# Kernel optimization log

Measured on AMD Instinct MI355X. Metric: run time of the kernel, lower is better.

## Reference

```python
"""Two-layer hybrid diffusion backbone over latent tokens with an un-noised context prefix.

Layer i uses token mixer (i mod 2): 0 = bidirectional mLSTM (xLSTM matrix memory, chunkwise with a
running-max stabiliser), 1 = bidirectional multi-scale retention (RetNet, chunkwise-recurrent).
Every layer is a macaron: half SwiGLU FFN -> token mixer -> half SwiGLU FFN. Each sub-layer is
pre-RMSNorm with adaLN shift/scale/gate from SiLU(cond) through a per-layer linear map
(cond = c for latent tokens, c_ctx for context tokens). Context tokens share all weights, read only
context, and the final context scan state of each direction seeds that direction's latent scan.

Inputs:  x (BATCH, SEQ, D_MODEL), c (BATCH, D_MODEL), ctx (BATCH, CTX_LEN, D_MODEL), c_ctx (D_MODEL,)
Output:  (BATCH, SEQ, D_MODEL) latent stream after the final RMSNorm.
"""
import jax, jax.numpy as jnp
from jax import lax

D_MODEL = 1024
BATCH = 4
SEQ = 8192
DEPTH = 2

GRID_W = 64
CTX_LEN = 256
N_MIXERS = 2
CHUNK = 128
D_FF = 2816
FFN_RES = 0.5
NORM_EPS = 1e-6
N_MOD = 9

M_HEADS = 8
M_DK = D_MODEL // 16
M_DV = D_MODEL // M_HEADS
M_QK = M_HEADS * M_DK
M_V = M_HEADS * M_DV
CONV_W = 5
M_IN = 2 * M_QK + 2 * M_V + 4 * M_HEADS
M_INIT = -1e30

R_HEADS = 4
R_DK = D_MODEL // R_HEADS
R_DV = 2 * R_DK
R_QK = R_HEADS * R_DK
R_V = R_HEADS * R_DV
R_IN = 2 * R_QK + 2 * R_V
ROPE_BASE = 10000.0

N_A = (DEPTH + 1) // 2
N_B = DEPTH // 2


F32 = jnp.float32


def rmsnorm(h, g):
    hf = h.astype(F32)
    y = hf * lax.rsqrt(jnp.mean(hf * hf, axis=-1, keepdims=True) + NORM_EPS)
    return (y * g.astype(F32)).astype(h.dtype)


def modnorm(h, g, mod, j):
    return rmsnorm(h, g) * (1 + mod[:, :, 3 * j + 1]) + mod[:, :, 3 * j]


def swiglu(h, w13, w2):
    a, b = jnp.split(h @ w13, 2, axis=-1)
    return (jax.nn.silu(a) * b) @ w2


def half_ffn(h, mod, g, w13, w2, j):
    return h + FFN_RES * mod[:, :, 3 * j + 2] * swiglu(modnorm(h, g, mod, j), w13, w2)


def to_heads(a, n_heads):
    B, T, _ = a.shape
    return a.reshape(B, T, n_heads, -1).transpose(0, 2, 1, 3)


def head_norm(o):
    mu = jnp.mean(o, axis=-1, keepdims=True)
    var = jnp.mean(jnp.square(o - mu), axis=-1, keepdims=True)
    o = (o - mu) * lax.rsqrt(var + NORM_EPS)
    B, H, T, d = o.shape
    return o.transpose(0, 2, 1, 3).reshape(B, T, H * d)


def to_chunks(a):
    B, H, T = a.shape[:3]
    a = a.reshape(B, H, T // CHUNK, CHUNK, *a.shape[3:])
    return jnp.moveaxis(a, 2, 0)


def from_chunks(a):
    a = jnp.moveaxis(a, 0, 2)
    return a.reshape(a.shape[0], a.shape[1], -1, *a.shape[4:])


def centred_dwconv(a, w):
    C = a.shape[-1]
    return lax.conv_general_dilated(
        a, w[:, None, :].astype(a.dtype), window_strides=(1,),
        padding=[(CONV_W // 2, CONV_W // 2)],
        dimension_numbers=("NWC", "WIO", "NWC"), feature_group_count=C)


def run_bidirectional(scan_fw, scan_bw, ctx_fw, ctx_bw, lat_fw, lat_bw, init):
    """Forward and backward scans; each latent scan starts from its direction's final context state."""
    flip = lambda xs: tuple(jnp.flip(a, axis=2) for a in xs)
    oc_f, st_f = scan_fw(ctx_fw, init)
    ox_f, _ = scan_fw(lat_fw, st_f)
    oc_b, st_b = scan_bw(flip(ctx_bw), init)
    ox_b, _ = scan_bw(flip(lat_bw), st_b)
    return oc_f + jnp.flip(oc_b, axis=2), ox_f + jnp.flip(ox_b, axis=2)


def mlstm_scan(inputs, state):
    """Stabilised chunkwise mLSTM. inputs: q,k (B,H,T,dk), v (B,H,T,dv), i-preact, log f (B,H,T).
    state: (C (B,H,dk,dv), n (B,H,dk), m (B,H)), true memory = C * exp(m)."""
    tri = jnp.tril(jnp.ones((CHUNK, CHUNK), dtype=bool))

    def step(carry, inp):
        C, n, m = carry
        q, k, v, ig, lf = inp
        b = jnp.cumsum(lf, axis=-1)
        a = b + m[..., None]
        d = jnp.where(tri, b[..., :, None] - b[..., None, :] + ig[..., None, :], -jnp.inf)
        m_t = jnp.maximum(a, jnp.max(d, axis=-1))
        w_inter = jnp.exp(a - m_t)
        s = jnp.einsum("bhtd,bhsd->bhts", q, k) * jnp.exp(d - m_t[..., None])
        num = w_inter[..., None] * jnp.einsum("bhtd,bhde->bhte", q, C) + jnp.einsum("bhts,bhse->bhte", s, v)
        den = w_inter * jnp.einsum("bhtd,bhd->bht", q, n) + jnp.sum(s, axis=-1)
        h = num / jnp.maximum(jnp.abs(den), jnp.exp(-m_t))[..., None]
        g_prev = b[..., -1] + m
        g_s = b[..., -1:] - b + ig
        m_new = jnp.maximum(g_prev, jnp.max(g_s, axis=-1))
        w_prev = jnp.exp(g_prev - m_new)
        w_s = jnp.exp(g_s - m_new[..., None])
        C = w_prev[..., None, None] * C + jnp.einsum("bhs,bhsd,bhse->bhde", w_s, k, v)
        n = w_prev[..., None] * n + jnp.einsum("bhs,bhsd->bhd", w_s, k)
        return (C, n, m_new), h

    state, h = lax.scan(step, state, tuple(to_chunks(a) for a in inputs))
    return from_chunks(h), state


def retention_scan(inputs, R, lg):
    """Chunkwise-recurrent retention. inputs: q,k (B,H,T,dk), v (B,H,T,dv); R (B,H,dk,dv); lg (H,) log decay."""
    pos = jnp.arange(CHUNK, dtype=F32)
    diff = pos[:, None] - pos[None, :]
    dec = jnp.exp(jnp.where(diff >= 0, diff[None] * lg[:, None, None], -jnp.inf))
    xi = jnp.exp((pos[None] + 1.0) * lg[:, None])
    zeta = jnp.exp((CHUNK - 1.0 - pos)[None] * lg[:, None])
    g_chunk = jnp.exp(CHUNK * lg)

    def step(R, inp):
        q, k, v = inp
        s = jnp.einsum("bhtd,bhsd->bhts", q, k) * dec
        o = jnp.einsum("bhts,bhse->bhte", s, v) + jnp.einsum("bhtd,bhde->bhte", q, R) * xi[..., None]
        R = g_chunk[:, None, None] * R + jnp.einsum("bhsd,bhse->bhde", k * zeta[..., None], v)
        return R, o

    R, o = lax.scan(step, R, tuple(to_chunks(a) for a in inputs))
    return from_chunks(o), R


def axial_rope(a, rows):
    """2D rotary on latent tokens: first half of the rotation pairs by row, second half by column."""
    n_pairs = a.shape[-1] // 2
    n_f = n_pairs // 2
    inv = jnp.power(ROPE_BASE, -jnp.arange(n_f, dtype=F32) / n_f)
    row = jnp.broadcast_to(jnp.arange(rows, dtype=F32)[:, None], (rows, GRID_W)).reshape(-1)
    col = jnp.broadcast_to(jnp.arange(GRID_W, dtype=F32)[None, :], (rows, GRID_W)).reshape(-1)
    ang = jnp.concatenate([row[:, None] * inv, col[:, None] * inv], axis=-1)
    cos, sin = jnp.cos(ang), jnp.sin(ang)
    ap = a.reshape(*a.shape[:-1], n_pairs, 2)
    ae, ao = ap[..., 0], ap[..., 1]
    return jnp.stack([ae * cos - ao * sin, ae * sin + ao * cos], axis=-1).reshape(a.shape)


def mlstm_mixer(hc, hx, w_in, gate_b, conv_w, norm_g, w_out, with_ctx_out):
    def project(h):
        B, T, _ = h.shape
        u = h @ w_in
        qk, v, o, gates = jnp.split(u, [2 * M_QK, 2 * M_QK + M_V, 2 * M_QK + 2 * M_V], axis=-1)
        qk = jax.nn.silu(centred_dwconv(qk, conv_w))
        q, k = jnp.split(qk, 2, axis=-1)
        q = to_heads(q, M_HEADS).astype(F32)
        k = to_heads(k, M_HEADS).astype(F32) * (M_DK ** -0.5)
        v = to_heads(v, M_HEADS).astype(F32)
        g = (gates + gate_b).astype(F32).reshape(B, T, 4, M_HEADS).transpose(2, 0, 3, 1)
        fw = (q, k, v, g[0], jax.nn.log_sigmoid(g[1]))
        bw = (q, k, v, g[2], jax.nn.log_sigmoid(g[3]))
        return fw, bw, o

    c_fw, c_bw, oc = project(hc)
    x_fw, x_bw, ox = project(hx)
    B = hx.shape[0]
    init = (jnp.zeros((B, M_HEADS, M_DK, M_DV), F32), jnp.zeros((B, M_HEADS, M_DK), F32),
            jnp.full((B, M_HEADS), M_INIT, F32))
    hc_sum, hx_sum = run_bidirectional(mlstm_scan, mlstm_scan, c_fw, c_bw, x_fw, x_bw, init)

    def out(hs, o, ref):
        y = head_norm(hs) * norm_g.astype(F32) * jax.nn.sigmoid(o.astype(F32))
        return y.astype(ref.dtype) @ w_out

    yx = out(hx_sum, ox, hx)
    yc = out(hc_sum, oc, hc) if with_ctx_out else None
    return yx, yc


def retention_mixer(hc, hx, rows, w_in, decay_logit, norm_g, w_out, with_ctx_out):
    def project(h, rope):
        u = h @ w_in
        q, k, v, g = jnp.split(u, [R_QK, 2 * R_QK, 2 * R_QK + R_V], axis=-1)
        q = to_heads(q, R_HEADS).astype(F32)
        k = to_heads(k, R_HEADS).astype(F32) * (R_DK ** -0.5)
        v = to_heads(v, R_HEADS).astype(F32)
        if rope:
            q, k = axial_rope(q, rows), axial_rope(k, rows)
        return (q, k, v), g

    lg = jax.nn.log_sigmoid(decay_logit.astype(F32))
    c_in, gc = project(hc, False)
    x_in, gx = project(hx, True)
    B = hx.shape[0]
    init = jnp.zeros((B, R_HEADS, R_DK, R_DV), F32)
    scan_fw = lambda inp, st: retention_scan(inp, st, lg[0])
    scan_bw = lambda inp, st: retention_scan(inp, st, lg[1])
    oc_sum, ox_sum = run_bidirectional(scan_fw, scan_bw, c_in, c_in, x_in, x_in, init)

    def out(o, g, ref):
        y = head_norm(o) * norm_g.astype(F32) * jax.nn.silu(g.astype(F32))
        return y.astype(ref.dtype) @ w_out

    yx = out(ox_sum, gx, hx)
    yc = out(oc_sum, gc, hc) if with_ctx_out else None
    return yx, yc


def setup_inputs(seed: int = 0) -> dict:
    key = jax.random.key(seed)
    ks = jax.random.split(key, 20)
    nrm = lambda k, shape, s: jax.random.normal(k, shape, F32) * s
    x = nrm(ks[0], (BATCH, SEQ, D_MODEL), 1.0)
    c = nrm(ks[1], (BATCH, D_MODEL), 1.0)
    ctx = nrm(ks[2], (BATCH, CTX_LEN, D_MODEL), 1.0)
    c_ctx = nrm(ks[3], (D_MODEL,), 1.0)
    mod_w = nrm(ks[4], (DEPTH, D_MODEL, N_MOD * D_MODEL), 0.5 * D_MODEL ** -0.5)
    mod_b = nrm(ks[5], (DEPTH, N_MOD * D_MODEL), 0.01)
    norm_g = 1.0 + nrm(ks[6], (DEPTH, 3, D_MODEL), 0.01)
    ffn_w13 = nrm(ks[7], (DEPTH, 2, D_MODEL, 2 * D_FF), D_MODEL ** -0.5)
    ffn_w2 = nrm(ks[8], (DEPTH, 2, D_FF, D_MODEL), D_FF ** -0.5)
    m_w_in = nrm(ks[9], (N_A, D_MODEL, M_IN), D_MODEL ** -0.5)
    f_bias = jnp.linspace(3.0, 6.0, M_HEADS, dtype=F32)
    zero_h = jnp.zeros((M_HEADS,), F32)
    m_gate_b = jnp.concatenate([zero_h, f_bias, zero_h, f_bias]) + nrm(ks[10], (N_A, 4 * M_HEADS), 0.1)
    m_conv_w = nrm(ks[11], (N_A, CONV_W, 2 * M_QK), CONV_W ** -0.5)
    m_norm_g = 1.0 + nrm(ks[12], (N_A, M_V), 0.01)
    m_w_out = nrm(ks[13], (N_A, M_V, D_MODEL), M_V ** -0.5)
    r_w_in = nrm(ks[14], (N_B, D_MODEL, R_IN), D_MODEL ** -0.5)
    decay0 = jnp.log(jnp.exp2(5.0 + jnp.arange(R_HEADS, dtype=F32)) - 1.0)
    r_decay = decay0 + nrm(ks[15], (N_B, 2, R_HEADS), 0.05)
    r_norm_g = 1.0 + nrm(ks[16], (N_B, R_V), 0.01)
    r_w_out = nrm(ks[17], (N_B, R_V, D_MODEL), R_V ** -0.5)
    final_g = 1.0 + nrm(ks[18], (D_MODEL,), 0.01)
    return {"x": x, "c": c, "ctx": ctx, "c_ctx": c_ctx, "mod_w": mod_w, "mod_b": mod_b,
            "norm_g": norm_g, "ffn_w13": ffn_w13, "ffn_w2": ffn_w2, "m_w_in": m_w_in,
            "m_gate_b": m_gate_b, "m_conv_w": m_conv_w, "m_norm_g": m_norm_g, "m_w_out": m_w_out,
            "r_w_in": r_w_in, "r_decay": r_decay, "r_norm_g": r_norm_g, "r_w_out": r_w_out,
            "final_g": final_g}


def reference(x, c, ctx, c_ctx, mod_w, mod_b, norm_g, ffn_w13, ffn_w2, m_w_in, m_gate_b, m_conv_w,
              m_norm_g, m_w_out, r_w_in, r_decay, r_norm_g, r_w_out, final_g):
    B, T, D = x.shape
    rows = T // GRID_W
    sc = jax.nn.silu(c)
    scc = jax.nn.silu(c_ctx)
    for i in range(DEPTH):
        mod_x = (sc @ mod_w[i] + mod_b[i]).reshape(B, 1, N_MOD, D)
        mod_c = (scc @ mod_w[i] + mod_b[i]).reshape(1, 1, N_MOD, D)
        last = i == DEPTH - 1
        j = i // N_MIXERS
        x = half_ffn(x, mod_x, norm_g[i, 0], ffn_w13[i, 0], ffn_w2[i, 0], 0)
        ctx = half_ffn(ctx, mod_c, norm_g[i, 0], ffn_w13[i, 0], ffn_w2[i, 0], 0)
        hx = modnorm(x, norm_g[i, 1], mod_x, 1)
        hc = modnorm(ctx, norm_g[i, 1], mod_c, 1)
        if i % N_MIXERS == 0:
            yx, yc = mlstm_mixer(hc, hx, m_w_in[j], m_gate_b[j], m_conv_w[j], m_norm_g[j], m_w_out[j], not last)
        else:
            yx, yc = retention_mixer(hc, hx, rows, r_w_in[j], r_decay[j], r_norm_g[j], r_w_out[j], not last)
        x = x + mod_x[:, :, 5] * yx
        x = half_ffn(x, mod_x, norm_g[i, 2], ffn_w13[i, 1], ffn_w2[i, 1], 2)
        if not last:
            ctx = ctx + mod_c[:, :, 5] * yc
            ctx = half_ffn(ctx, mod_c, norm_g[i, 2], ffn_w13[i, 1], ffn_w2[i, 1], 2)
    return rmsnorm(x, final_g)
```

## Files before the change

### kernel.hip

```cpp
#include <hip/hip_runtime.h>
#include <hip/hip_cooperative_groups.h>
#include <cstdio>
#include <cstring>
namespace cg = cooperative_groups;

typedef unsigned short u16;
typedef short bf16x8 __attribute__((ext_vector_type(8)));
typedef short s16x4 __attribute__((ext_vector_type(4)));
typedef float f32x4 __attribute__((ext_vector_type(4)));
typedef unsigned u32x4 __attribute__((ext_vector_type(4)));
typedef unsigned u32x2 __attribute__((ext_vector_type(2)));
#define LAS __attribute__((address_space(3)))
typedef LAS unsigned char* ldsp;

#define NT 33792
#define NL 32768
#define LDS_BYTES 155648

enum { PH_INIT = 0, PH_NORM, PH_GEMM, PH_MCONV, PH_MA, PH_MB, PH_MC, PH_RA, PH_RB, PH_RC, PH_FINAL, PH_NOP };
enum { EPI_SWIGLU = 0, EPI_RESID, EPI_MLSTM_U, EPI_RET_U, EPI_GATE };

struct Phase { int type, M, N, K; int i0, i1; float f0; int pad; const void* A; const void* B; void* O; const void* X; };
#define MAXPH 56
#ifndef SPLITF
#define SPLITF 1
#endif
#define NSPL (SPLITF ? 11 : 0)
#ifndef DUP_TYPES
#define DUP_TYPES 0u
#endif
#ifndef DUP_EPIS
#define DUP_EPIS 0u
#endif
struct Ctx {
  const float *x, *c, *ctx, *c_ctx, *mod_w, *mod_b, *norm_g, *w13, *w2, *m_w_in, *m_gate_b, *m_conv_w, *m_norm_g, *m_w_out, *r_w_in, *r_decay, *r_norm_g, *r_w_out, *final_g;
  float* out; float* modv; float* rope; float* gates; float* mst_n; float* mst_s; float* xr;
  u16* hb; u16* wb; u16* big; u16* y; unsigned* bar; float* part; float* part2;
};
struct Params { Ctx c; int nph; int pad; Phase ph[MAXPH]; };

typedef __bf16 bf16x2_t __attribute__((ext_vector_type(2)));
__device__ __forceinline__ u16 f2bf(float f) { return __builtin_bit_cast(u16, (__bf16)f); }
__device__ __forceinline__ float bf2f(u16 b) { return __uint_as_float(((unsigned)b) << 16); }
__device__ __forceinline__ unsigned pack2(float a, float b) { bf16x2_t v; v[0] = (__bf16)a; v[1] = (__bf16)b; return __builtin_bit_cast(unsigned, v); }
__device__ __forceinline__ float lo2f(unsigned w) { return __uint_as_float(w << 16); }
__device__ __forceinline__ float hi2f(unsigned w) { return __uint_as_float(w & 0xffff0000u); }
__device__ __forceinline__ float4 ldnt4(const float4* p) { const f32x4 v = __builtin_nontemporal_load((const f32x4*)p); return make_float4(v[0], v[1], v[2], v[3]); }
__device__ __forceinline__ void stnt4(float4* p, float4 v) { f32x4 t; t[0] = v.x; t[1] = v.y; t[2] = v.z; t[3] = v.w; __builtin_nontemporal_store(t, (f32x4*)p); }
__device__ __forceinline__ float siluf(float a) { return a * __builtin_amdgcn_rcpf(1.f + __expf(-a)); }
__device__ __forceinline__ float sigmf(float a) { return __builtin_amdgcn_rcpf(1.f + __expf(-a)); }
__device__ __forceinline__ float logsig(float a) { return fminf(a, 0.f) - log1pf(expf(-fabsf(a))); }

__device__ __forceinline__ bf16x8 frag_row(ldsp base, int pitch, int idx0, int k0, int lane) {
  return *(const LAS bf16x8*)(base + (idx0 + (lane & 15)) * pitch + (k0 + 8 * (lane >> 4)) * 2);
}
__device__ __forceinline__ bf16x8 frag_tr(ldsp base, int pitch, int idx0, int k0, int lane) {
  const int g = lane >> 4, li = lane & 15, q = li >> 2, p = li & 3;
  ldsp a = base + (k0 + 8 * g + q) * pitch + (idx0 + 4 * p) * 2;
  s16x4 lo = __builtin_amdgcn_ds_read_tr16_b64_v4i16((LAS s16x4*)a);
  s16x4 hi = __builtin_amdgcn_ds_read_tr16_b64_v4i16((LAS s16x4*)(a + 4 * pitch));
  bf16x8 r; r[0] = lo[0]; r[1] = lo[1]; r[2] = lo[2]; r[3] = lo[3]; r[4] = hi[0]; r[5] = hi[1]; r[6] = hi[2]; r[7] = hi[3]; return r;
}
#define LDS_BAR() do { asm volatile("s_waitcnt lgkmcnt(0)" ::: "memory"); __builtin_amdgcn_s_barrier(); asm volatile("" ::: "memory"); } while (0)
#define SWEEP(NT, DEPTH, FRAG, A, ACC) do { bf16x8 bq_[DEPTH]; \
    _Pragma("unroll") for (int n_ = 0; n_ < DEPTH; ++n_) bq_[n_] = FRAG(n_); __builtin_amdgcn_sched_barrier(0); \
    _Pragma("unroll") for (int n_ = 0; n_ < NT; ++n_) { const bf16x8 cur_ = bq_[n_ % DEPTH]; if (n_ + DEPTH < NT) bq_[n_ % DEPTH] = FRAG(n_ + DEPTH); ACC[n_] = MFMA16(A, cur_, ACC[n_]); __builtin_amdgcn_sched_barrier(0); } } while (0)
#define MFMA16(a, b, c) __builtin_amdgcn_mfma_f32_16x16x32_bf16((a), (b), (c), 0, 0, 0)
__device__ __forceinline__ float shx(float v, int m, int lane) { return __int_as_float(__builtin_amdgcn_ds_bpermute((lane ^ m) << 2, __float_as_int(v))); }
__device__ __forceinline__ float shup(float v, int d, int lane, float ident) { const int src = lane - d; const float r = __int_as_float(__builtin_amdgcn_ds_bpermute(src << 2, __float_as_int(v))); return src >= 0 ? r : ident; }
__device__ __forceinline__ float shdn(float v, int d, int lane, float ident) { const int src = lane + d; const float r = __int_as_float(__builtin_amdgcn_ds_bpermute(src << 2, __float_as_int(v))); return src < 64 ? r : ident; }
__device__ __forceinline__ float lane63(float v) { return __int_as_float(__builtin_amdgcn_readlane(__float_as_int(v), 63)); }
__device__ __forceinline__ float red16l(float v, int lane) { v += shx(v, 1, lane); v += shx(v, 2, lane); v += shx(v, 4, lane); v += shx(v, 8, lane); return v; }

namespace pg8 {
constexpr int BM = 256, BK = 64, HALF = 128, HTB = HALF * BK * 2, NXCD = 8, WGM = 8;
__device__ __forceinline__ int lds_byte(int r, int c) { const int st = (r >> 4) * 2 + (c >> 5), rr = r & 15, cc = c & 31, ob = rr * 64 + cc * 2; return st * 1024 + (ob ^ (((ob >> 9) & 1) << 5)); }
__device__ __forceinline__ void stage_rc(int b, int& R, int& C) { const int st = b / 1024, sb = b % 1024, swz = sb ^ (((sb >> 9) & 1) << 5); R = (st >> 1) * 16 + swz / 64; C = (st & 1) * 32 + (swz % 64) / 2; }
struct Unit { int pm, pn, k0, nt, at; };
struct StaticOrder {
  int nM, nN, nwg, G, c, nsplit, nsu, ntf;
  __device__ void init(int M, int N, int K, int split, int G_, int c_) { nM = M / BM; nN = N / BM; nsplit = 0; nsu = 0; ntf = K / BK;
    if (split) { nM = NL / BM; nsplit = K / 256; nsu = (M / BM - nM) * nN * nsplit; }
    nwg = nM * nN; G = G_; c = c_; }
  __device__ bool next(int i, Unit& u) const {
    const long L = (long)i * G + c;
    int pm = 0, pn = 0, k0 = 0, nt = ntf, at = 0; bool ok = true;
    if (L >= nwg) {
      const long s = L - nwg;
      if (s >= nsu) ok = false;
      else { const int ks = (int)(s % nsplit), r = (int)(s / nsplit); pn = r % nN; pm = nM + r / nN; k0 = ks * 256; nt = 4; at = ks + 1; }
    } else {
      int wgid = (int)L; { const int q = nwg / NXCD, r = nwg % NXCD, xcd = wgid % NXCD, off = wgid / NXCD; wgid = (xcd < r ? xcd * (q + 1) : r * (q + 1) + (xcd - r) * q) + off; }
      const int nig = WGM * nN, gid = wgid / nig, fm = gid * WGM, gsz = (nM - fm) < WGM ? (nM - fm) : WGM;
      pm = fm + ((wgid % nig) % gsz); pn = (wgid % nig) / gsz;
    }
    u.pm = pm; u.pn = pn; u.k0 = k0; u.nt = nt; u.at = at; return ok;
  }
};
}

__device__ __forceinline__ int perm32(int rho) { const int n = rho >> 4, i = rho & 15; return 8 * (i >> 2) + 4 * n + (i & 3); }
__device__ __forceinline__ void epi_apply(const Phase& ph, const Ctx& c, const f32x4 (&acc)[2][2][4][2], int pm, int pn, int at, int wr, int wc, int fr, int fq) {
  const int row0 = pm * 256 + wr * 64 + fr;
  const int epi = ph.i0;
  if (epi == EPI_SWIGLU) {
    u16* O = (u16*)ph.O;
    const int hc = pn * 128 + wc * 32 + fq * 8;
#pragma unroll
    for (int ai = 0; ai < 2; ++ai)
#pragma unroll
      for (int m = 0; m < 4; ++m) {
        const size_t row = row0 + ai * 128 + m * 16;
        const f32x4 a0 = acc[ai][0][m][0], b0 = acc[ai][1][m][0], a1 = acc[ai][0][m][1], b1 = acc[ai][1][m][1];
        u32x4 o; o.x = pack2(siluf(a0[0]) * b0[0], siluf(a0[1]) * b0[1]); o.y = pack2(siluf(a0[2]) * b0[2], siluf(a0[3]) * b0[3]);
        o.z = pack2(siluf(a1[0]) * b1[0], siluf(a1[1]) * b1[1]); o.w = pack2(siluf(a1[2]) * b1[2], siluf(a1[3]) * b1[3]);
        *(u32x4*)(O + row * 2816 + hc) = o;
      }
  } else if (epi == EPI_RESID) {
    float* X = (float*)ph.O; const float* gate = (const float*)ph.X; const float f0 = ph.f0;
    const int r256 = pm * 256; const int set = r256 < NL ? (r256 >> 13) : 4;
    const float* Xs = ((ph.i1 & 2) && r256 < NL) ? c.x : (const float*)X;
    gate += (size_t)set * 9216;
    if (at) {
      float* P = ((ph.i1 & 4) ? c.part2 : c.part) + ((size_t)(at - 1) * 1024 - NL) * 1024;
#pragma unroll
      for (int bj = 0; bj < 2; ++bj)
#pragma unroll
        for (int n = 0; n < 2; ++n) {
          const int col = pn * 256 + bj * 128 + wc * 32 + n * 16 + fq * 4;
#pragma unroll
          for (int ai = 0; ai < 2; ++ai)
#pragma unroll
            for (int m = 0; m < 4; ++m) { const size_t row = row0 + ai * 128 + m * 16; *(f32x4*)(P + row * 1024 + col) = acc[ai][bj][m][n]; }
        }
    } else {
#pragma unroll
      for (int bj = 0; bj < 2; ++bj)
#pragma unroll
        for (int n = 0; n < 2; ++n) {
          const int col = pn * 256 + bj * 128 + wc * 32 + n * 16 + fq * 4;
          const f32x4 g = *(const f32x4*)(gate + col);
#pragma unroll
          for (int ai = 0; ai < 2; ++ai)
#pragma unroll
            for (int m = 0; m < 4; ++m) {
              const size_t row = row0 + ai * 128 + m * 16;
              f32x4 xv = *(const f32x4*)(Xs + row * 1024 + col); const f32x4 a = acc[ai][bj][m][n];
              xv[0] += f0 * g[0] * a[0]; xv[1] += f0 * g[1] * a[1]; xv[2] += f0 * g[2] * a[2]; xv[3] += f0 * g[3] * a[3];
              *(f32x4*)(X + row * 1024 + col) = xv;
            }
        }
    }
  } else if (epi == EPI_MLSTM_U) {
    if (pn < 12) {
      u16* O = (u16*)ph.O;
#pragma unroll
      for (int ai = 0; ai < 2; ++ai)
#pragma unroll
        for (int m = 0; m < 4; ++m) {
          const size_t row = row0 + ai * 128 + m * 16;
#pragma unroll
          for (int bj = 0; bj < 2; ++bj) {
            const int col = pn * 256 + bj * 128 + wc * 32 + fq * 8; const f32x4 a0 = acc[ai][bj][m][0], a1 = acc[ai][bj][m][1];
            u32x4 o; o.x = pack2(a0[0], a0[1]); o.y = pack2(a0[2], a0[3]); o.z = pack2(a1[0], a1[1]); o.w = pack2(a1[2], a1[3]);
            *(u32x4*)(O + row * 3072 + col) = o;
          }
        }
    } else if (wc == 0) {
      float* G = c.gates; const float* gb = c.m_gate_b;
#pragma unroll
      for (int n = 0; n < 2; ++n) {
        const int col = fq * 8 + n * 4; const f32x4 b = *(const f32x4*)(gb + col);
#pragma unroll
        for (int ai = 0; ai < 2; ++ai)
#pragma unroll
          for (int m = 0; m < 4; ++m) {
            const size_t row = row0 + ai * 128 + m * 16; const f32x4 a = acc[ai][0][m][n];
            f32x4 o; o[0] = a[0] + b[0]; o[1] = a[1] + b[1]; o[2] = a[2] + b[2]; o[3] = a[3] + b[3];
            *(f32x4*)(G + row * 32 + col) = o;
          }
      }
    }
  } else if (epi == EPI_RET_U) {
    u16* O = (u16*)ph.O; const float* rope = c.rope;
    const bool dorope = (pn < 4) && (pm * 256 < NL);
#pragma unroll
    for (int ai = 0; ai < 2; ++ai)
#pragma unroll
      for (int m = 0; m < 4; ++m) {
        const size_t row = row0 + ai * 128 + m * 16; const int t = (int)(row & 8191);
#pragma unroll
        for (int bj = 0; bj < 2; ++bj) {
          const int col = pn * 256 + bj * 128 + wc * 32 + fq * 8; f32x4 a0 = acc[ai][bj][m][0], a1 = acc[ai][bj][m][1];
          if (dorope) {
            const int p0 = (col & 255) >> 1;
            const f32x4 c0 = *(const f32x4*)(rope + ((size_t)t * 128 + p0) * 2), c1 = *(const f32x4*)(rope + ((size_t)t * 128 + p0) * 2 + 4);
            const float e0 = a0[0] * c0[0] - a0[1] * c0[1], o0 = a0[0] * c0[1] + a0[1] * c0[0];
            const float e1 = a0[2] * c0[2] - a0[3] * c0[3], o1 = a0[2] * c0[3] + a0[3] * c0[2];
            const float e2 = a1[0] * c1[0] - a1[1] * c1[1], o2 = a1[0] * c1[1] + a1[1] * c1[0];
            const float e3 = a1[2] * c1[2] - a1[3] * c1[3], o3 = a1[2] * c1[3] + a1[3] * c1[2];
            a0[0] = e0; a0[1] = o0; a0[2] = e1; a0[3] = o1; a1[0] = e2; a1[1] = o2; a1[2] = e3; a1[3] = o3;
          }
          u32x4 o; o.x = pack2(a0[0], a0[1]); o.y = pack2(a0[2], a0[3]); o.z = pack2(a1[0], a1[1]); o.w = pack2(a1[2], a1[3]);
          *(u32x4*)(O + row * 2048 + col) = o;
        }
      }
  } else {
    u16* O = (u16*)ph.O;
#pragma unroll
    for (int ai = 0; ai < 2; ++ai)
#pragma unroll
      for (int m = 0; m < 4; ++m) {
        const size_t row = row0 + ai * 128 + m * 16;
#pragma unroll
        for (int bj = 0; bj < 2; ++bj) {
          const int col = pn * 256 + bj * 128 + wc * 32 + fq * 8; const f32x4 a0 = acc[ai][bj][m][0], a1 = acc[ai][bj][m][1];
          u32x4* yp = (u32x4*)(O + row * 2048 + col); u32x4 yv = *yp;
          yv.x = pack2(lo2f(yv.x) * siluf(a0[0]), hi2f(yv.x) * siluf(a0[1])); yv.y = pack2(lo2f(yv.y) * siluf(a0[2]), hi2f(yv.y) * siluf(a0[3]));
          yv.z = pack2(lo2f(yv.z) * siluf(a1[0]), hi2f(yv.z) * siluf(a1[1])); yv.w = pack2(lo2f(yv.w) * siluf(a1[2]), hi2f(yv.w) * siluf(a1[3]));
          *yp = yv;
        }
      }
  }
}

__device__ __forceinline__ void gemm_phase(ldsp lds, const Phase& ph, const Ctx& c) {
  using namespace pg8;
  int tid = threadIdx.x; asm volatile("" : "+v"(tid)); const int wid = __builtin_amdgcn_readfirstlane(tid >> 6), lane = tid & 63, wr = wid >> 2, wc = wid & 3, fr = lane & 15, fq = lane >> 4;
  const int K = ph.K;
  StaticOrder S; S.init(ph.M, ph.N, ph.K, ph.i1 & 1, gridDim.x, blockIdx.x);
  unsigned voffA[2];
#pragma unroll
  for (int i = 0; i < 2; ++i) { int R, C; stage_rc(tid * 16 + i * 8192, R, C); voffA[i] = (unsigned)(R * K + C) * 2u; }
  const size_t kstep = (size_t)(BK * 2);
  const size_t hstep = (size_t)HALF * K * 2;
  const size_t tstep = 2 * hstep;
  const unsigned ldsw = (unsigned)wid * 1024u;
  const int aoff = lds_byte(wr * 64 + fr, fq * 8), boff = lds_byte(wc * 32 + fr, fq * 8);
#define PG8_SA(b, h) (((b) * 2 + (h)) * HTB)
#define PG8_SB(b, h) ((4 + (b) * 2 + (h)) * HTB)
#define PG8_STAGE(bufoff, gbase, voff) do { _Pragma("unroll") for (int _i = 0; _i < 2; ++_i) \
    __builtin_amdgcn_global_load_lds((const unsigned*)((const char*)(gbase) + (voff)[_i]), (LAS unsigned*)(lds + (bufoff) + ldsw + _i * 8192), 16, 0, 0); } while (0)
#define PG8_LDA(dst, b, h) do { _Pragma("unroll") for (int m = 0; m < 4; ++m) _Pragma("unroll") for (int k = 0; k < 2; ++k) dst[m][k] = *(const LAS bf16x8*)(lds + PG8_SA(b, h) + aoff + m * 2048 + k * 1024); } while (0)
#define PG8_LDB(dst, b, h) do { _Pragma("unroll") for (int n = 0; n < 2; ++n) _Pragma("unroll") for (int k = 0; k < 2; ++k) dst[n][k] = *(const LAS bf16x8*)(lds + PG8_SB(b, h) + boff + n * 2048 + k * 1024); } while (0)
#define PG8_MMA(ai, bj, At, Bt) do { __builtin_amdgcn_s_setprio(1); _Pragma("unroll") for (int m = 0; m < 4; ++m) _Pragma("unroll") for (int n = 0; n < 2; ++n) _Pragma("unroll") for (int k = 0; k < 2; ++k) \
    acc[ai][bj][m][n] = __builtin_amdgcn_mfma_f32_16x16x32_bf16(Bt[n][k], At[m][k], acc[ai][bj][m][n], 0, 0, 0); __builtin_amdgcn_s_setprio(0); } while (0)
#define PG8_WAIT_V(n) asm volatile("s_waitcnt vmcnt(" #n ")" ::: "memory")
#define PG8_WAIT_L(n) asm volatile("s_waitcnt lgkmcnt(" #n ")" ::: "memory")
#define PG8_BAR __builtin_amdgcn_s_barrier()
#define PG8_SCHED __builtin_amdgcn_sched_barrier(0)
  Unit cur, nxt; int ui = 0;
  if (!S.next(0, cur)) return;
  f32x4 acc[2][2][4][2];
#pragma unroll
  for (int a = 0; a < 2; ++a)
#pragma unroll
    for (int b = 0; b < 2; ++b)
#pragma unroll
      for (int m = 0; m < 4; ++m)
#pragma unroll
        for (int n = 0; n < 2; ++n) acc[a][b][m][n] = (f32x4){0.f, 0.f, 0.f, 0.f};
  bf16x8 At[4][2], B0[2][2], B1[2][2];
  const char* cA = (const char*)ph.A + (size_t)cur.pm * tstep + (size_t)cur.k0 * 2; const char* cB = (const char*)ph.B + (size_t)cur.pn * tstep + (size_t)cur.k0 * 2;
  PG8_STAGE(PG8_SB(0, 0), cB, voffA); PG8_STAGE(PG8_SA(0, 0), cA, voffA); PG8_STAGE(PG8_SB(0, 1), cB + hstep, voffA); PG8_STAGE(PG8_SA(0, 1), cA + hstep, voffA);
  if (wr == 1) PG8_BAR;
  PG8_WAIT_V(4); PG8_BAR;
  PG8_STAGE(PG8_SB(1, 0), cB + kstep, voffA); PG8_STAGE(PG8_SA(1, 0), cA + kstep, voffA); PG8_STAGE(PG8_SB(1, 1), cB + hstep + kstep, voffA);
  PG8_WAIT_V(6); PG8_BAR;
  for (;;) {
    const bool has_next = S.next(ui + 1, nxt);
    const char* nA = has_next ? (const char*)ph.A + (size_t)nxt.pm * tstep + (size_t)nxt.k0 * 2 : cA; const char* nB = has_next ? (const char*)ph.B + (size_t)nxt.pn * tstep + (size_t)nxt.k0 * 2 : cB;
    const int nt = cur.nt;
    for (int t = 0; t < nt; t += 2) {
      const bool last = (t == nt - 2);
      const char* a1 = cA + (size_t)(t + 1) * kstep;
      const char* a2 = last ? nA : cA + (size_t)(t + 2) * kstep; const char* b2 = last ? nB : cB + (size_t)(t + 2) * kstep;
      const char* a3 = a2 + kstep; const char* b3 = b2 + kstep;
      PG8_LDB(B0, 0, 0); PG8_SCHED; PG8_LDA(At, 0, 0); PG8_STAGE(PG8_SA(1, 1), a1 + hstep, voffA);
      PG8_WAIT_L(8); PG8_BAR; PG8_WAIT_L(0); PG8_MMA(0, 0, At, B0); PG8_BAR; PG8_SCHED;
      PG8_LDB(B1, 0, 1); PG8_STAGE(PG8_SB(0, 0), b2, voffA);
      PG8_BAR; PG8_WAIT_L(0); PG8_MMA(0, 1, At, B1); PG8_BAR;
      PG8_LDA(At, 0, 1); PG8_STAGE(PG8_SA(0, 0), a2, voffA);
      PG8_BAR; PG8_WAIT_L(0); PG8_MMA(1, 0, At, B0); PG8_BAR; PG8_SCHED;
      PG8_STAGE(PG8_SB(0, 1), b2 + hstep, voffA);
      PG8_WAIT_V(6); PG8_BAR; PG8_MMA(1, 1, At, B1); PG8_BAR;
      PG8_LDB(B0, 1, 0); PG8_SCHED; PG8_LDA(At, 1, 0); PG8_STAGE(PG8_SA(0, 1), a2 + hstep, voffA);
      PG8_WAIT_L(8); PG8_BAR; PG8_WAIT_L(0); PG8_MMA(0, 0, At, B0); PG8_BAR; PG8_SCHED;
      PG8_LDB(B1, 1, 1); PG8_STAGE(PG8_SB(1, 0), b3, voffA);
      PG8_BAR; PG8_WAIT_L(0); PG8_MMA(0, 1, At, B1); PG8_BAR;
      PG8_LDA(At, 1, 1); PG8_STAGE(PG8_SA(1, 0), a3, voffA);
      PG8_BAR; PG8_WAIT_L(0); PG8_MMA(1, 0, At, B0); PG8_BAR; PG8_SCHED;
      PG8_STAGE(PG8_SB(1, 1), b3 + hstep, voffA);
      PG8_WAIT_V(6); PG8_BAR; PG8_MMA(1, 1, At, B1); PG8_BAR;
    }
    epi_apply(ph, c, acc, cur.pm, cur.pn, cur.at, wr, wc, fr, fq);
    if (!has_next) break;
#pragma unroll
    for (int a = 0; a < 2; ++a)
#pragma unroll
      for (int b = 0; b < 2; ++b)
#pragma unroll
        for (int m = 0; m < 4; ++m)
#pragma unroll
          for (int n = 0; n < 2; ++n) acc[a][b][m][n] = (f32x4){0.f, 0.f, 0.f, 0.f};
    cur = nxt; cA = nA; cB = nB; ++ui;
  }
  PG8_WAIT_V(0);
  if (wr == 0) PG8_BAR;
  PG8_BAR;
}

__device__ void phase_init(ldsp lds, const Ctx& c) {
  int tid = threadIdx.x; asm volatile("" : "+v"(tid)); const int wid = tid >> 6, lane = tid & 63;
  LAS float* sc = (LAS float*)lds;
  LAS float* red = (LAS float*)(lds + 20480);
  for (int i = tid; i < 5120; i += 512) { const int s = i >> 10, k = i & 1023; const float v = s < 4 ? c.c[s * 1024 + k] : c.c_ctx[k]; sc[i] = siluf(v); }
  __syncthreads();
  for (int item = blockIdx.x; item < 288; item += gridDim.x) {
    const int l = item / 144, j0 = (item % 144) * 64;
    const float* w = c.mod_w + (size_t)l * 1024 * 9216 + j0 + lane;
    float a0 = 0, a1 = 0, a2 = 0, a3 = 0, a4 = 0;
    for (int k = wid * 128; k < wid * 128 + 128; ++k) {
      const float wv = w[(size_t)k * 9216];
      a0 += sc[k] * wv; a1 += sc[1024 + k] * wv; a2 += sc[2048 + k] * wv; a3 += sc[3072 + k] * wv; a4 += sc[4096 + k] * wv;
    }
    red[(wid * 5 + 0) * 64 + lane] = a0; red[(wid * 5 + 1) * 64 + lane] = a1; red[(wid * 5 + 2) * 64 + lane] = a2; red[(wid * 5 + 3) * 64 + lane] = a3; red[(wid * 5 + 4) * 64 + lane] = a4;
    __syncthreads();
    if (tid < 320) { const int s = tid >> 6; float v = 0; for (int ww = 0; ww < 8; ++ww) v += red[(ww * 5 + s) * 64 + lane];
      c.modv[(size_t)(l * 5 + s) * 9216 + j0 + lane] = v + c.mod_b[l * 9216 + j0 + lane]; }
    __syncthreads();
  }
  const size_t gt = (size_t)blockIdx.x * 512 + tid, gs = (size_t)gridDim.x * 512;
  for (size_t i = gt; i < (size_t)8192 * 128; i += gs) {
    const int t = (int)(i >> 7), p = (int)(i & 127); const int f = p & 63; const int pos = p < 64 ? (t >> 6) : (t & 63);
    const double inv = (double)exp2f(-(float)f * 0.20762050593046015f);
    const double rev = (double)pos * inv * 0.15915494309189535; const float fr = (float)(rev - rint(rev));
    c.rope[i * 2] = __builtin_amdgcn_cosf(fr); c.rope[i * 2 + 1] = __builtin_amdgcn_sinf(fr);
  }
  const float4* cs = (const float4*)c.ctx; float4* xd = (float4*)c.xr;
  for (size_t i = gt; i < (size_t)(NT - NL) * 256; i += gs) xd[(size_t)NL * 256 + i] = cs[i];
}

struct TileD { const float* src; u16* dst; int ld, nvalid, sc0, K, n0, k0, perm; float scale; };
__device__ __forceinline__ void tile_desc(const Ctx& c, int kind, int l, int f, int it, TileD& d) {
  const float* src; u16* dst; int ld, nvalid, sc0, K, n0, k0, perm = 1; float scale = 1.f;
  if (kind == 0) {
    if (it < 1408) { const int nb = it >> 4, kb = it & 15; const int pn = nb >> 2, q = nb & 3;
      src = c.w13 + (size_t)(l * 2 + f) * 1024 * 5632; dst = c.wb; ld = 5632; nvalid = 5632; sc0 = (q < 2 ? 0 : 2816) + 128 * pn + (q & 1) * 64; K = 1024; n0 = nb * 64; k0 = kb * 64; }
    else { const int i2 = it - 1408; const int nb = i2 / 44, kb = i2 % 44;
      perm = 0; src = c.w2 + (size_t)(l * 2 + f) * 2816 * 1024; dst = c.wb + (size_t)5632 * 1024; ld = 1024; nvalid = 1024; sc0 = nb * 64; K = 2816; n0 = nb * 64; k0 = kb * 64; }
  } else if (kind == 1) {
    if (it < 832) { const int nb = it >> 4, kb = it & 15; src = c.m_w_in; dst = c.wb; ld = 3104; nvalid = 3104; sc0 = nb * 64; K = 1024; n0 = nb * 64; k0 = kb * 64; }
    else { const int i2 = it - 832; const int nb = i2 >> 4, kb = i2 & 15; perm = 0; src = c.m_w_out; dst = c.wb + (size_t)3328 * 1024; ld = 1024; nvalid = 1024; sc0 = nb * 64; K = 1024; n0 = nb * 64; k0 = kb * 64; }
  } else {
    if (it < 1536) { const int nb = it >> 4, kb = it & 15; const int n = nb * 64; int s0;
      if (n < 4096) { const int hp = n >> 11, r = n & 2047; if (r < 512) s0 = hp * 512 + r; else if (r < 1024) { s0 = 1024 + hp * 512 + (r - 512); scale = 0.0625f; } else s0 = 2048 + hp * 1024 + (r - 1024); }
      else s0 = n;
      src = c.r_w_in; dst = c.wb; ld = 6144; nvalid = 6144; sc0 = s0; K = 1024; n0 = n; k0 = kb * 64; }
    else { const int i2 = it - 1536; const int nb = i2 >> 5, kb = i2 & 31; perm = 0; src = c.r_w_out; dst = c.wb + (size_t)6144 * 1024; ld = 1024; nvalid = 1024; sc0 = nb * 64; K = 2048; n0 = nb * 64; k0 = kb * 64; }
  }
  d.src = src; d.dst = dst; d.ld = ld; d.nvalid = nvalid; d.sc0 = sc0; d.K = K; d.n0 = n0; d.k0 = k0; d.perm = perm; d.scale = scale;
}
__device__ __forceinline__ void tile_load(const TileD& d, int tid, float4& v0, float4& v1) {
  const int kk = tid >> 4, c4 = (tid & 15) * 4; const int col = d.sc0 + c4;
  v0 = make_float4(0.f, 0.f, 0.f, 0.f); v1 = v0;
  if (col < d.nvalid) { const float* p = d.src + (size_t)(d.k0 + kk) * d.ld + col; v0 = *(const float4*)p; v1 = *(const float4*)(p + (size_t)32 * d.ld); }
}

__device__ void phase_norm(ldsp lds, const Phase& ph, const Ctx& c) {
  int tid = threadIdx.x; asm volatile("" : "+v"(tid)); const int wid = tid >> 6, lane = tid & 63;
  const int l = ph.i0, j = ph.i1, kind = ph.pad;
  {
    const int ntile = kind == 0 ? 2112 : (kind == 1 ? 1088 : 2048);
    LAS float* tile = (LAS float*)lds;
    TileD d; float4 p0, p1; int it = blockIdx.x;
    if (it < ntile) { tile_desc(c, kind, l, ph.K, it, d); tile_load(d, tid, p0, p1); }
#pragma unroll 1
    for (; it < ntile; it += gridDim.x) {
      const float sc = d.scale; const int dperm = d.perm; u16* dptr = d.dst + (size_t)(d.n0 + (tid >> 3)) * d.K + d.k0 + (tid & 7) * 8;
      { const int kk = tid >> 4, c4 = (tid & 15) * 4;
        tile[kk * 65 + c4] = p0.x * sc; tile[kk * 65 + c4 + 1] = p0.y * sc; tile[kk * 65 + c4 + 2] = p0.z * sc; tile[kk * 65 + c4 + 3] = p0.w * sc;
        tile[(kk + 32) * 65 + c4] = p1.x * sc; tile[(kk + 32) * 65 + c4 + 1] = p1.y * sc; tile[(kk + 32) * 65 + c4 + 2] = p1.z * sc; tile[(kk + 32) * 65 + c4 + 3] = p1.w * sc; }
      if (it + (int)gridDim.x < ntile) { tile_desc(c, kind, l, ph.K, it + gridDim.x, d); tile_load(d, tid, p0, p1); }
      __syncthreads();
      { const int nd = tid >> 3, kc = (tid & 7) * 8; const int n = dperm ? (nd & 32) + perm32(nd & 31) : nd; u32x4 o;
        o.x = pack2(tile[(kc + 0) * 65 + n], tile[(kc + 1) * 65 + n]); o.y = pack2(tile[(kc + 2) * 65 + n], tile[(kc + 3) * 65 + n]);
        o.z = pack2(tile[(kc + 4) * 65 + n], tile[(kc + 5) * 65 + n]); o.w = pack2(tile[(kc + 6) * 65 + n], tile[(kc + 7) * 65 + n]);
        *(u32x4*)dptr = o; }
      __syncthreads();
    }
  }
  const float* g = c.norm_g + (size_t)(l * 3 + j) * 1024;
  const int nsplit = ph.N >> 8; const float* pbase = (ph.N & 2) ? c.part2 : c.part;
  const int rstride = gridDim.x * 8;
  float4 nv[4];
  { const int row = blockIdx.x * 8 + wid;
    if (row < ph.M) { const float4* xp = (const float4*)((((ph.N & 1) && row < NL) ? c.x : c.xr) + (size_t)row * 1024);
#pragma unroll
      for (int i = 0; i < 4; ++i) nv[i] = ldnt4(xp + lane + 64 * i); } }
  for (int row = blockIdx.x * 8 + wid; row < ph.M; row += rstride) {
    float4 v[4]; float ss = 0.f;
#pragma unroll
    for (int i = 0; i < 4; ++i) v[i] = nv[i];
    { const int nrow = row + rstride;
      if (nrow < ph.M) { const float4* xp = (const float4*)((((ph.N & 1) && nrow < NL) ? c.x : c.xr) + (size_t)nrow * 1024);
#pragma unroll
        for (int i = 0; i < 4; ++i) nv[i] = ldnt4(xp + lane + 64 * i); } }
    if (nsplit > 0 && row >= NL) {
      const float4* gp = (const float4*)((const float*)ph.X + (size_t)4 * 9216);
#pragma unroll
      for (int i = 0; i < 4; ++i) { float4 a = make_float4(0.f, 0.f, 0.f, 0.f);
        for (int ks = 0; ks < nsplit; ++ks) { const float4 pv = ((const float4*)(pbase + ((size_t)ks * 1024 + (row - NL)) * 1024))[lane + 64 * i]; a.x += pv.x; a.y += pv.y; a.z += pv.z; a.w += pv.w; }
        const float4 g4 = gp[lane + 64 * i]; const float f0 = ph.f0;
        v[i].x += f0 * g4.x * a.x; v[i].y += f0 * g4.y * a.y; v[i].z += f0 * g4.z * a.z; v[i].w += f0 * g4.w * a.w;
        ((float4*)(c.xr + (size_t)row * 1024))[lane + 64 * i] = v[i]; }
    }
#pragma unroll
    for (int i = 0; i < 4; ++i) ss += v[i].x * v[i].x + v[i].y * v[i].y + v[i].z * v[i].z + v[i].w * v[i].w;
#pragma unroll
    for (int o = 1; o < 64; o <<= 1) ss += shx(ss, o, lane);
    const float rstd = rsqrtf(ss * (1.f / 1024.f) + 1e-6f);
    const int set = row < NL ? (row >> 13) : 4;
    const float* sh = c.modv + (size_t)(l * 5 + set) * 9216 + (3 * j) * 1024; const float* sc = sh + 1024;
#pragma unroll
    for (int i = 0; i < 4; ++i) {
      const int q = lane + 64 * i; const float4 g4 = ((const float4*)g)[q], s4 = ((const float4*)sh)[q], c4 = ((const float4*)sc)[q];
      u32x2 o; o.x = pack2(v[i].x * rstd * g4.x * (1.f + c4.x) + s4.x, v[i].y * rstd * g4.y * (1.f + c4.y) + s4.y);
      o.y = pack2(v[i].z * rstd * g4.z * (1.f + c4.z) + s4.z, v[i].w * rstd * g4.w * (1.f + c4.w) + s4.w);
      *(u32x2*)(c.hb + (size_t)row * 1024 + q * 4) = o;
    }
  }
}

__device__ void phase_final(const Ctx& c) {
  int tid = threadIdx.x; asm volatile("" : "+v"(tid)); const int wid = tid >> 6, lane = tid & 63;
  for (int row = blockIdx.x * 8 + wid; row < NL; row += gridDim.x * 8) {
    const float4* xp = (const float4*)(c.xr + (size_t)row * 1024);
    float4 v[4]; float ss = 0.f;
#pragma unroll
    for (int i = 0; i < 4; ++i) { v[i] = ldnt4(xp + lane + 64 * i); ss += v[i].x * v[i].x + v[i].y * v[i].y + v[i].z * v[i].z + v[i].w * v[i].w; }
#pragma unroll
    for (int o = 1; o < 64; o <<= 1) ss += shx(ss, o, lane);
    const float rstd = rsqrtf(ss * (1.f / 1024.f) + 1e-6f);
#pragma unroll
    for (int i = 0; i < 4; ++i) { const int q = lane + 64 * i; const float4 g4 = ((const float4*)c.final_g)[q];
      float4 o; o.x = v[i].x * rstd * g4.x; o.y = v[i].y * rstd * g4.y; o.z = v[i].z * rstd * g4.z; o.w = v[i].w * rstd * g4.w;
      stnt4((float4*)(c.out + (size_t)row * 1024) + q, o); }
  }
}

#define MPRE_ELEMS ((size_t)NT * 3072)
__device__ __forceinline__ int m_chunk_row0(int b, int dir, int cs) {
  if (cs < 2) { const int j = dir ? 1 - cs : cs; return NL + b * 256 + j * 128; }
  const int j = dir ? 65 - cs : cs - 2; return b * 8192 + j * 128;
}

__device__ void phase_mconv(const Ctx& c) {
  const u16* pre = c.big; const float* cw = c.m_conv_w;
  int tid = threadIdx.x; asm volatile("" : "+v"(tid)); const size_t gt = (size_t)blockIdx.x * 512 + tid, gs = (size_t)gridDim.x * 512;
  for (size_t i = gt; i < (size_t)NT * 128; i += gs) {
    const int r = (int)(i >> 7), cg = (int)(i & 127) * 8;
    int pos, len; if (r < NL) { pos = r & 8191; len = 8192; } else { pos = (r - NL) & 255; len = 256; }
    float a[8];
#pragma unroll
    for (int q = 0; q < 8; ++q) a[q] = 0.f;
#pragma unroll
    for (int j = 0; j < 5; ++j) {
      const int pp = pos + j - 2;
      if (pp >= 0 && pp < len) {
        const u32x4 u = *(const u32x4*)(pre + (size_t)(r + j - 2) * 3072 + cg);
        const float4 w0 = *(const float4*)(cw + j * 1024 + cg), w1 = *(const float4*)(cw + j * 1024 + cg + 4);
        a[0] += w0.x * lo2f(u.x); a[1] += w0.y * hi2f(u.x); a[2] += w0.z * lo2f(u.y); a[3] += w0.w * hi2f(u.y);
        a[4] += w1.x * lo2f(u.z); a[5] += w1.y * hi2f(u.z); a[6] += w1.z * lo2f(u.w); a[7] += w1.w * hi2f(u.w);
      }
    }
    const float sc = cg >= 512 ? 0.125f : 1.f;
    u32x4 o; o.x = pack2(siluf(a[0]) * sc, siluf(a[1]) * sc); o.y = pack2(siluf(a[2]) * sc, siluf(a[3]) * sc);
    o.z = pack2(siluf(a[4]) * sc, siluf(a[5]) * sc); o.w = pack2(siluf(a[6]) * sc, siluf(a[7]) * sc);
    *(u32x4*)(c.hb + (size_t)r * 1024 + cg) = o;
  }
}

__device__ void phase_ma(ldsp lds, const Ctx& c) {
  int tid = threadIdx.x; asm volatile("" : "+v"(tid)); const int wid = tid >> 6, lane = tid & 63;
  ldsp sK = lds; ldsp sV = lds + 128 * 144; LAS float* sf = (LAS float*)(lds + 128 * 144 + 128 * 272);
  const u16* pre = c.big; u16* mc = c.big + MPRE_ELEMS;
  for (int item = blockIdx.x; item < 2 * 4 * 8 * 65; item += gridDim.x) {
    const int cs = item % 65; const int sq = item / 65; const int h = sq & 7, b = (sq >> 3) & 3, dir = sq >> 5;
    const int row0 = m_chunk_row0(b, dir, cs);
    if (wid == 0) {
      const float* gp = c.gates + (size_t)(row0 + 2 * lane) * 32 + dir * 16 + h;
      const float ig0 = gp[0], lf0 = logsig(gp[8]), ig1 = gp[32], lf1 = logsig(gp[40]);
      const float s2 = lf0 + lf1; float inc = s2;
#pragma unroll
      for (int d = 1; d < 64; d <<= 1) inc += shup(inc, d, lane, 0.f);
      const float total = lane63(inc); const float ex = inc - s2;
      const float g0 = (dir ? ex : total - ex - lf0) + ig0;
      const float g1 = (dir ? ex + lf0 : total - ex - lf0 - lf1) + ig1;
      float mx = fmaxf(g0, g1);
#pragma unroll
      for (int m = 1; m < 64; m <<= 1) mx = fmaxf(mx, shx(mx, m, lane));
      sf[256 + 2 * lane] = __expf(g0 - mx); sf[257 + 2 * lane] = __expf(g1 - mx);
      if (lane == 0) { c.mst_s[4224 + sq * 66 + cs] = total; c.mst_s[sq * 66 + cs] = mx; }
    }
    __syncthreads();
    { const int row = tid >> 2, part = tid & 3; const float w = sf[256 + row];
      const u16* kp = c.hb + (size_t)(row0 + row) * 1024 + 512 + h * 64 + part * 16;
#pragma unroll
      for (int q = 0; q < 2; ++q) { const u32x4 u = *(const u32x4*)(kp + q * 8); u32x4 o;
        o.x = pack2(lo2f(u.x) * w, hi2f(u.x) * w); o.y = pack2(lo2f(u.y) * w, hi2f(u.y) * w); o.z = pack2(lo2f(u.z) * w, hi2f(u.z) * w); o.w = pack2(lo2f(u.w) * w, hi2f(u.w) * w);
        *(LAS u32x4*)(sK + row * 144 + part * 32 + q * 16) = o; }
      const u16* vp = pre + (size_t)(row0 + row) * 3072 + 1024 + h * 128 + part * 32;
#pragma unroll
      for (int q = 0; q < 4; ++q) *(LAS u32x4*)(sV + row * 272 + part * 64 + q * 16) = *(const u32x4*)(vp + q * 8);
    }
    __syncthreads();
    f32x4 acc[4];
#pragma unroll
    for (int n = 0; n < 4; ++n) acc[n] = (f32x4){0.f, 0.f, 0.f, 0.f};
#pragma unroll
    for (int k0 = 0; k0 < 128; k0 += 32) {
      const bf16x8 a = frag_tr(sV, 272, wid * 16, k0, lane);
#pragma unroll
      for (int n = 0; n < 4; ++n) { const bf16x8 bb = frag_tr(sK, 144, n * 16, k0, lane); acc[n] = MFMA16(a, bb, acc[n]); }
    }
    u16* dst = mc + (size_t)(sq * 66 + cs) * 8192;
#pragma unroll
    for (int n = 0; n < 4; ++n)
#pragma unroll
      for (int r = 0; r < 4; ++r) dst[(wid * 16 + 4 * (lane >> 4) + r) * 64 + n * 16 + (lane & 15)] = f2bf(acc[n][r]);
    { float s = 0.f;
#pragma unroll
      for (int p = 0; p < 16; ++p) s += bf2f(*(LAS u16*)(sK + (wid * 16 + p) * 144 + lane * 2));
      sf[384 + wid * 64 + lane] = s; }
    __syncthreads();
    if (tid < 64) { float s = 0.f;
#pragma unroll
      for (int w8 = 0; w8 < 8; ++w8) s += sf[384 + w8 * 64 + tid];
      c.mst_n[(size_t)(sq * 66 + cs) * 64 + tid] = s; }
    __syncthreads();
  }
}

__device__ void phase_mb(const Ctx& c) {
  int tid = threadIdx.x; asm volatile("" : "+v"(tid));
  u16* mc = c.big + MPRE_ELEMS;
  for (int item = blockIdx.x; item < 64 * 8; item += gridDim.x) {
    const int sq = item >> 3, slab = item & 7;
    unsigned* p = (unsigned*)(mc + (size_t)sq * 66 * 8192 + slab * 1024 + tid * 2);
    const bool nth = (slab == 0 && tid < 64);
    float* np = c.mst_n + (size_t)sq * 66 * 64 + tid;
    float m = -1e30f, c0 = 0.f, c1 = 0.f, cn = 0.f;
#pragma unroll 1
    for (int cb = 0; cb < 66; cb += 11) {
      unsigned loc[11]; float nl[11], bl[11], ml[11];
#pragma unroll
      for (int q = 0; q < 11; ++q) { const int cs = cb + q; loc[q] = 0u; nl[q] = 0.f; bl[q] = 0.f; ml[q] = 0.f;
        if (cs < 65) { loc[q] = p[(size_t)cs * 4096]; bl[q] = c.mst_s[4224 + sq * 66 + cs]; ml[q] = c.mst_s[sq * 66 + cs]; if (nth) nl[q] = np[cs * 64]; } }
#pragma unroll
      for (int q = 0; q < 11; ++q) { const int cs = cb + q;
        p[(size_t)cs * 4096] = pack2(c0, c1);
        if (nth) np[cs * 64] = cn;
        if (slab == 0 && tid == 0) c.mst_s[8448 + sq * 66 + cs] = m;
        if (cs < 65) {
          const float mn = fmaxf(bl[q] + m, ml[q]); const float wp = __expf(bl[q] + m - mn), wl = __expf(ml[q] - mn);
          c0 = wp * c0 + wl * lo2f(loc[q]); c1 = wp * c1 + wl * hi2f(loc[q]); cn = wp * cn + wl * nl[q]; m = mn;
        } }
    }
  }
}

__device__ void phase_mc(ldsp lds, const Ctx& c) {
  int tid = threadIdx.x; asm volatile("" : "+v"(tid)); const int wid = tid >> 6, lane = tid & 63;
  ldsp sQ = lds, sK = lds + 18432, sV = lds + 36864, sP = lds + 71680, sC0 = lds + 106496, sC1 = lds + 124928;
  LAS float* sf = (LAS float*)(lds + 143360);
  const u16* pre = c.big; const u16* mc = c.big + MPRE_ELEMS;
  for (int item = blockIdx.x; item < 4 * 8 * 66; item += gridDim.x) {
    const int j = item % 66; const int bh = item / 66; const int h = bh & 7, b = bh >> 3;
    const int row0 = j < 2 ? NL + b * 256 + j * 128 : b * 8192 + (j - 2) * 128;
    const int csf = j, csb = j < 2 ? 1 - j : 67 - j;
    const int sqf = b * 8 + h, sqb = 32 + b * 8 + h;
    const int d2 = tid >> 7, po = tid & 127;
    if (wid < 2) {
      const int dd = wid;
      const float* gp = c.gates + (size_t)(row0 + 2 * lane) * 32 + dd * 16 + h;
      const float ig0 = gp[0], lf0 = logsig(gp[8]), ig1 = gp[32], lf1 = logsig(gp[40]);
      const float s2 = lf0 + lf1; float inc = s2;
#pragma unroll
      for (int d = 1; d < 64; d <<= 1) inc += shup(inc, d, lane, 0.f);
      const float total = lane63(inc); const float ex = inc - s2;
      const float bb0 = dd ? total - ex : ex + lf0;
      const float bb1 = dd ? total - ex - lf0 : ex + s2;
      const float e0 = ig0 - bb0, e1 = ig1 - bb1, e01 = fmaxf(e0, e1);
      const float mpre = c.mst_s[8448 + (dd ? sqb * 66 + csb : sqf * 66 + csf)];
      float pm0, pm1;
      if (!dd) { float P = e01;
#pragma unroll
        for (int d = 1; d < 64; d <<= 1) P = fmaxf(P, shup(P, d, lane, -3.0e38f));
        const float xp = shup(P, 1, lane, -3.0e38f); pm0 = fmaxf(xp, e0); pm1 = fmaxf(xp, e01); }
      else { float S = e01;
#pragma unroll
        for (int d = 1; d < 64; d <<= 1) S = fmaxf(S, shdn(S, d, lane, -3.0e38f));
        const float xs = shdn(S, 1, lane, -3.0e38f); pm1 = fmaxf(xs, e1); pm0 = fmaxf(xs, e01); }
      const float M0 = fmaxf(mpre, pm0), M1 = fmaxf(mpre, pm1);
      const int o = dd * 128 + 2 * lane;
      sf[768 + o] = bb0; sf[769 + o] = bb1; sf[256 + o] = e0; sf[257 + o] = e1; sf[512 + o] = M0; sf[513 + o] = M1;
      sf[1024 + o] = __expf(mpre - M0); sf[1025 + o] = __expf(mpre - M1);
    }
    if (tid >= 256 && tid < 384) { const int q = tid - 256; const int d3 = q >> 6, dd = q & 63; sf[1536 + q] = c.mst_n[(size_t)(d3 ? sqb * 66 + csb : sqf * 66 + csf) * 64 + dd]; }
    { const int row = tid >> 2, part = tid & 3;
      const u16* qp = c.hb + (size_t)(row0 + row) * 1024 + h * 64 + part * 16;
#pragma unroll
      for (int q = 0; q < 2; ++q) { *(LAS u32x4*)(sQ + row * 144 + part * 32 + q * 16) = *(const u32x4*)(qp + q * 8); *(LAS u32x4*)(sK + row * 144 + part * 32 + q * 16) = *(const u32x4*)(qp + 512 + q * 8); }
      const u16* vp = pre + (size_t)(row0 + row) * 3072 + 1024 + h * 128 + part * 32;
#pragma unroll
      for (int q = 0; q < 4; ++q) *(LAS u32x4*)(sV + row * 272 + part * 64 + q * 16) = *(const u32x4*)(vp + q * 8);
      const u16* cf = mc + (size_t)(sqf * 66 + csf) * 8192 + row * 64 + part * 16; const u16* cb = mc + (size_t)(sqb * 66 + csb) * 8192 + row * 64 + part * 16;
#pragma unroll
      for (int q = 0; q < 2; ++q) { *(LAS u32x4*)(sC0 + row * 144 + part * 32 + q * 16) = *(const u32x4*)(cf + q * 8); *(LAS u32x4*)(sC1 + row * 144 + part * 32 + q * 16) = *(const u32x4*)(cb + q * 8); }
    }
    __syncthreads();
    { const int row = tid >> 2, part = tid & 3; float qf = 0.f, qb = 0.f;
#pragma unroll
      for (int q = 0; q < 2; ++q) { const u32x4 u = *(const LAS u32x4*)(sQ + row * 144 + part * 32 + q * 16); const int d0 = part * 16 + q * 8;
        const float v0 = lo2f(u.x), v1 = hi2f(u.x), v2 = lo2f(u.y), v3 = hi2f(u.y), v4 = lo2f(u.z), v5 = hi2f(u.z), v6 = lo2f(u.w), v7 = hi2f(u.w);
        qf += v0 * sf[1536 + d0] + v1 * sf[1537 + d0] + v2 * sf[1538 + d0] + v3 * sf[1539 + d0] + v4 * sf[1540 + d0] + v5 * sf[1541 + d0] + v6 * sf[1542 + d0] + v7 * sf[1543 + d0];
        qb += v0 * sf[1600 + d0] + v1 * sf[1601 + d0] + v2 * sf[1602 + d0] + v3 * sf[1603 + d0] + v4 * sf[1604 + d0] + v5 * sf[1605 + d0] + v6 * sf[1606 + d0] + v7 * sf[1607 + d0]; }
      qf += shx(qf, 1, lane); qf += shx(qf, 2, lane); qb += shx(qb, 1, lane); qb += shx(qb, 2, lane);
      if (part == 0) { sf[1280 + row] = qf; sf[1408 + row] = qb; } }
    f32x4 accS[8];
#pragma unroll
    for (int n = 0; n < 8; ++n) accS[n] = (f32x4){0.f, 0.f, 0.f, 0.f};
#pragma unroll
    for (int k0 = 0; k0 < 64; k0 += 32) {
      const bf16x8 a = frag_row(sQ, 144, wid * 16, k0, lane);
#pragma unroll
      for (int n = 0; n < 8; ++n) { const bf16x8 bb = frag_row(sK, 144, n * 16, k0, lane); accS[n] = MFMA16(a, bb, accS[n]); }
    }
    __syncthreads();
    f32x4 hs[8];
#pragma unroll
    for (int n = 0; n < 8; ++n) hs[n] = (f32x4){0.f, 0.f, 0.f, 0.f};
    const int tb = wid * 16 + 4 * (lane >> 4), sl = lane & 15;
#pragma unroll 1
    for (int dir = 0; dir < 2; ++dir) {
      float rs[4] = {0.f, 0.f, 0.f, 0.f}; float Mt[4];
#pragma unroll
      for (int r = 0; r < 4; ++r) Mt[r] = sf[512 + dir * 128 + tb + r];
#pragma unroll
      for (int n = 0; n < 8; ++n) { const int s = n * 16 + sl; const float es = sf[256 + dir * 128 + s];
#pragma unroll
        for (int r = 0; r < 4; ++r) { const int t = tb + r; const bool in = dir ? (s >= t) : (s <= t);
          const float pv = in ? accS[n][r] * __expf(es - Mt[r]) : 0.f; rs[r] += pv; *(LAS u16*)(sP + t * 272 + s * 2) = f2bf(pv); } }
#pragma unroll
      for (int r = 0; r < 4; ++r) rs[r] = red16l(rs[r], lane);
      float wi4[4], inv4[4];
#pragma unroll
      for (int r = 0; r < 4; ++r) { const int t = tb + r; const float wi = sf[1024 + dir * 128 + t];
        const float den = wi * sf[1280 + dir * 128 + t] + rs[r]; const float mt = sf[768 + dir * 128 + t] + Mt[r];
        wi4[r] = wi; inv4[r] = 1.f / fmaxf(fabsf(den), __expf(-mt)); }
      ldsp sC = dir ? sC1 : sC0;
#pragma unroll
      for (int eh = 0; eh < 2; ++eh) {
        f32x4 a1[4], a2[4];
#pragma unroll
        for (int n = 0; n < 4; ++n) { a1[n] = (f32x4){0.f, 0.f, 0.f, 0.f}; a2[n] = (f32x4){0.f, 0.f, 0.f, 0.f}; }
#pragma unroll
        for (int k0 = 0; k0 < 128; k0 += 32) { const bf16x8 a = frag_row(sP, 272, wid * 16, k0, lane);
#pragma unroll

#define FR_(n) frag_tr(sV, 272, (eh * 4 + (n)) * 16, k0, lane)
          SWEEP(4, 4, FR_, a, a1);
#undef FR_
        }
#pragma unroll
        for (int k0 = 0; k0 < 64; k0 += 32) { const bf16x8 a = frag_row(sQ, 144, wid * 16, k0, lane);
#pragma unroll

#define FR_(n) frag_row(sC, 144, (eh * 4 + (n)) * 16, k0, lane)
          SWEEP(4, 4, FR_, a, a2);
#undef FR_
        }
#pragma unroll
        for (int r = 0; r < 4; ++r)
#pragma unroll
          for (int n = 0; n < 4; ++n) hs[eh * 4 + n][r] += (a1[n][r] + wi4[r] * a2[n][r]) * inv4[r];
      }
    }
#pragma unroll
    for (int r = 0; r < 4; ++r) {
      float s = 0.f;
#pragma unroll
      for (int n = 0; n < 8; ++n) s += hs[n][r];
      const float mu = red16l(s, lane) * (1.f / 128.f); float v = 0.f;
#pragma unroll
      for (int n = 0; n < 8; ++n) { const float d = hs[n][r] - mu; v += d * d; }
      const float rstd = rsqrtf(red16l(v, lane) * (1.f / 128.f) + 1e-6f);
      const size_t row = row0 + tb + r;
#pragma unroll
      for (int n = 0; n < 8; ++n) { const int e = h * 128 + n * 16 + sl;
        const float og = bf2f(pre[row * 3072 + 2048 + e]);
        c.y[row * 1024 + e] = f2bf((hs[n][r] - mu) * rstd * c.m_norm_g[e] * sigmf(og)); }
    }
    __syncthreads();
  }
}

#define RUQ_ELEMS ((size_t)NT * 2048)
__device__ __forceinline__ float ret_lg(const Ctx& c, int dir, int h) { return logsig(c.r_decay[dir * 4 + h]); }

__device__ void phase_ra(ldsp lds, const Phase& ph, const Ctx& c) {
  int tid = threadIdx.x; asm volatile("" : "+v"(tid)); const int wid = tid >> 6, lane = tid & 63;
  ldsp sV = lds; ldsp sK = lds + 64 * 272;
  const u16* uq = c.big; u16* rst = c.big + RUQ_ELEMS; const int hp = ph.i0;
  for (int item = blockIdx.x; item < 1024; item += gridDim.x) {
    const int eq = item & 3, J = (item >> 2) & 15, hl = (item >> 6) & 1, b = (item >> 7) & 3, dir = item >> 9;
    const int sq = (dir * 4 + b) * 2 + hl; const float lg = ret_lg(c, dir, hp * 2 + hl);
    int row0, L; if (J == 0) { row0 = NL + b * 256; L = 256; } else { L = 512; row0 = b * 8192 + (dir ? 16 - J : J - 1) * 512; }
    f32x4 acc[16];
#pragma unroll
    for (int n = 0; n < 16; ++n) acc[n] = (f32x4){0.f, 0.f, 0.f, 0.f};
    const u16* vp = uq + (size_t)(row0 + (tid >> 4)) * 2048 + 1024 + hl * 512 + eq * 128 + (tid & 15) * 8;
    const u16* kp = uq + (size_t)(row0 + (tid >> 5)) * 2048 + 512 + hl * 256 + (tid & 31) * 8;
    u32x4 pv[2], pk[4];
#pragma unroll
    for (int q = 0; q < 2; ++q) pv[q] = *(const u32x4*)(vp + (size_t)q * 32 * 2048);
#pragma unroll
    for (int q = 0; q < 4; ++q) pk[q] = *(const u32x4*)(kp + (size_t)q * 16 * 2048);
    LDS_BAR();
#pragma unroll 1
    for (int s0 = 0; s0 < L; s0 += 64) {
      {
#pragma unroll
        for (int q = 0; q < 2; ++q) *(LAS u32x4*)(sV + (q * 32 + (tid >> 4)) * 272 + (tid & 15) * 16) = pv[q];
#pragma unroll
        for (int q = 0; q < 4; ++q) { const int krow = q * 16 + (tid >> 5); const int o = s0 + krow; const float z = __expf(lg * (float)(dir ? o : L - 1 - o)); const u32x4 u = pk[q]; u32x4 w;
          w.x = pack2(lo2f(u.x) * z, hi2f(u.x) * z); w.y = pack2(lo2f(u.y) * z, hi2f(u.y) * z); w.z = pack2(lo2f(u.z) * z, hi2f(u.z) * z); w.w = pack2(lo2f(u.w) * z, hi2f(u.w) * z);
          *(LAS u32x4*)(sK + krow * 528 + (tid & 31) * 16) = w; }
      }
      if (s0 + 64 < L) {
        const size_t adv = (size_t)(s0 + 64) * 2048;
#pragma unroll
        for (int q = 0; q < 2; ++q) pv[q] = *(const u32x4*)(vp + adv + (size_t)q * 32 * 2048);
#pragma unroll
        for (int q = 0; q < 4; ++q) pk[q] = *(const u32x4*)(kp + adv + (size_t)q * 16 * 2048);
      }
      LDS_BAR();
#pragma unroll
      for (int k0 = 0; k0 < 64; k0 += 32) { const bf16x8 a0 = frag_tr(sV, 272, (wid >> 1) * 32, k0, lane), a1 = frag_tr(sV, 272, (wid >> 1) * 32 + 16, k0, lane);
        bf16x8 bq[4];
#pragma unroll
        for (int n = 0; n < 4; ++n) bq[n] = frag_tr(sK, 528, (wid & 1) * 128 + n * 16, k0, lane);
        __builtin_amdgcn_sched_barrier(0);
#pragma unroll
        for (int n = 0; n < 8; ++n) { const bf16x8 cur = bq[n & 3]; if (n + 4 < 8) bq[n & 3] = frag_tr(sK, 528, (wid & 1) * 128 + (n + 4) * 16, k0, lane);
          acc[n] = MFMA16(a0, cur, acc[n]); acc[8 + n] = MFMA16(a1, cur, acc[8 + n]); __builtin_amdgcn_sched_barrier(0); }
      }
      LDS_BAR();
    }
    u16* dst = rst + (size_t)(sq * 16 + J) * 131072 + (size_t)(eq * 128 + (wid >> 1) * 32 + 4 * (lane >> 4)) * 256 + (wid & 1) * 128 + (lane & 15);
#pragma unroll
    for (int mi = 0; mi < 2; ++mi)
#pragma unroll
      for (int n = 0; n < 8; ++n)
#pragma unroll
        for (int r = 0; r < 4; ++r) dst[(mi * 16 + r) * 256 + n * 16] = f2bf(acc[mi * 8 + n][r]);
  }
}

__device__ void phase_rb(const Phase& ph, const Ctx& c) {
  int tid = threadIdx.x; asm volatile("" : "+v"(tid)); u16* rst = c.big + RUQ_ELEMS; const int hp = ph.i0;
  for (int item = blockIdx.x; item < 16 * 32; item += gridDim.x) {
    const int sq = item >> 5, slab = item & 31; const int hl = sq & 1, dir = sq >> 3;
    const float g512 = __expf(512.f * ret_lg(c, dir, hp * 2 + hl));
    u32x4* p = (u32x4*)(rst + (size_t)sq * 16 * 131072 + slab * 4096 + tid * 8);
    float cr[8];
#pragma unroll
    for (int q = 0; q < 8; ++q) cr[q] = 0.f;
    u32x4 uu[16];
#pragma unroll
    for (int J = 0; J < 16; ++J) uu[J] = p[(size_t)J * 16384];
#pragma unroll
    for (int J = 0; J < 16; ++J) {
      const u32x4 u = uu[J];
      cr[0] = g512 * cr[0] + lo2f(u.x); cr[1] = g512 * cr[1] + hi2f(u.x); cr[2] = g512 * cr[2] + lo2f(u.y); cr[3] = g512 * cr[3] + hi2f(u.y);
      cr[4] = g512 * cr[4] + lo2f(u.z); cr[5] = g512 * cr[5] + hi2f(u.z); cr[6] = g512 * cr[6] + lo2f(u.w); cr[7] = g512 * cr[7] + hi2f(u.w);
      u32x4 o; o.x = pack2(cr[0], cr[1]); o.y = pack2(cr[2], cr[3]); o.z = pack2(cr[4], cr[5]); o.w = pack2(cr[6], cr[7]);
      p[(size_t)J * 16384] = o;
    }
  }
}

__device__ __forceinline__ bf16x8 scale_frag(bf16x8 a, float s) {
  bf16x8 r;
#pragma unroll
  for (int q = 0; q < 8; ++q) r[q] = (short)f2bf(bf2f((u16)a[q]) * s);
  return r;
}

__device__ void phase_rc(ldsp lds, const Phase& ph, const Ctx& c) {
  int tid = threadIdx.x; asm volatile("" : "+v"(tid)); const int wid = tid >> 6, lane = tid & 63;
  ldsp sQ = lds, sKP = lds + 67584, sV = lds + 102400;
  const u16* uq = c.big; const u16* rst = c.big + RUQ_ELEMS; const int hp = ph.i0;
  for (int item = blockIdx.x; item < 512; item += gridDim.x) {
    const int i = item & 3, Jo = (item >> 2) & 15, hl = (item >> 6) & 1, b = item >> 7;
    const int h = hp * 2 + hl; const float lgf = ret_lg(c, 0, h), lgb = ret_lg(c, 1, h);
    const int rowb = b * 8192 + Jo * 512;
    const unsigned kofs = (unsigned)((rowb + (tid >> 4)) * 2048 + 512 + hl * 256 + (tid & 15) * 8);
    const unsigned vofs = (unsigned)((rowb + (tid >> 6)) * 2048 + 1024 + hl * 512 + (tid & 63) * 8);
    const unsigned rofs = (unsigned)((tid >> 2) * 256 + (tid & 3) * 8);
    const u16* rs0 = rst + (size_t)(((0 * 4 + b) * 2 + hl) * 16 + Jo) * 131072;
    const u16* rs1 = rst + (size_t)(((1 * 4 + b) * 2 + hl) * 16 + (15 - Jo)) * 131072;
#define kbase (uq + kofs)
#define vbase (uq + vofs)
#define rbase0 (rs0 + rofs)
#define rbase1 (rs1 + rofs)
    const unsigned dK = (unsigned)((tid >> 4) * 272 + (tid & 15) * 16), dV = (unsigned)((tid >> 6) * 1040 + (tid & 63) * 16), dR = (unsigned)((tid >> 2) * 80 + (tid & 3) * 16);
    constexpr int KQ = 32 * 2048, VQ = 8 * 2048, RQ = 128 * 256, KD = 32 * 272, VD = 8 * 1040, RD = 128 * 80;
    u32x4 pf[4];
#pragma unroll
    for (int q = 0; q < 4; ++q) pf[q] = *(const u32x4*)(kbase + q * KQ);
    { const int row = tid >> 5, ch = tid & 31; const u16* qp = uq + (size_t)(rowb + i * 128 + row) * 2048 + hl * 256 + ch * 8;
#pragma unroll
      for (int q = 0; q < 8; ++q) *(LAS u32x4*)(sQ + (q * 16 + row) * 528 + ch * 16) = *(const u32x4*)(qp + (size_t)q * 16 * 2048); }
    f32x4 acc[32];
#pragma unroll
    for (int n = 0; n < 32; ++n) acc[n] = (f32x4){0.f, 0.f, 0.f, 0.f};
    const int tb = wid * 16 + 4 * (lane >> 4), sl = lane & 15;
#pragma unroll 1
    for (int j = 0; j < 4; ++j) {
      f32x4 accS[8];
#pragma unroll
      for (int n = 0; n < 8; ++n) accS[n] = (f32x4){0.f, 0.f, 0.f, 0.f};
#pragma unroll 1
      for (int dh = 0; dh < 2; ++dh) {
        LDS_BAR();
#pragma unroll
        for (int q = 0; q < 4; ++q) *(LAS u32x4*)(sKP + dK + q * KD) = pf[q];
        { const u16* src = dh == 0 ? kbase + (size_t)j * 128 * 2048 + 128 : vbase + (size_t)(j * 128) * 2048; const int qs = dh == 0 ? KQ : VQ;
#pragma unroll
          for (int q = 0; q < 4; ++q) pf[q] = *(const u32x4*)(src + q * qs); }
        LDS_BAR();
#pragma unroll
        for (int k0 = 0; k0 < 128; k0 += 32) { const bf16x8 a = frag_row(sQ, 528, wid * 16, dh * 128 + k0, lane);
#pragma unroll
          for (int n = 0; n < 8; ++n) { const bf16x8 bb = frag_row(sKP, 272, n * 16, k0, lane); accS[n] = MFMA16(a, bb, accS[n]); } }
      }
      LDS_BAR();
#pragma unroll
      for (int n = 0; n < 8; ++n) { const int os = j * 128 + n * 16 + sl;
#pragma unroll
        for (int r = 0; r < 4; ++r) { const int t = tb + r; const int df = i * 128 + t - os;
          float w = 0.f; if (df >= 0) w += __expf(lgf * (float)df); if (df <= 0) w += __expf(-lgb * (float)df);
          *(LAS u16*)(sKP + t * 272 + (n * 16 + sl) * 2) = f2bf(accS[n][r] * w); } }
#pragma unroll 1
      for (int s4 = 0; s4 < 4; ++s4) {
        LDS_BAR();
#pragma unroll
        for (int q = 0; q < 4; ++q) *(LAS u32x4*)(sV + dV + q * VD) = pf[q];
        { const u16* src = s4 < 3 ? vbase + (size_t)(j * 128 + (s4 + 1) * 32) * 2048 : (j < 3 ? kbase + (size_t)(j + 1) * 128 * 2048 : rbase0); const int qs = s4 < 3 ? VQ : (j < 3 ? KQ : RQ);
#pragma unroll
          for (int q = 0; q < 4; ++q) pf[q] = *(const u32x4*)(src + q * qs); }
        LDS_BAR();
        const bf16x8 a = frag_row(sKP, 272, wid * 16, s4 * 32, lane);
#pragma unroll

#define FR_(n) frag_tr(sV, 1040, (n) * 16, 0, lane)
        SWEEP(32, 6, FR_, a, acc);
#undef FR_
      }
    }
#pragma unroll 1
    for (int dir = 0; dir < 2; ++dir) {
      const int off = i * 128 + wid * 16 + sl;
      const float xi = dir ? __expf(lgb * (float)(512 - off)) : __expf(lgf * (float)(off + 1));
#pragma unroll 1
      for (int ds = 0; ds < 8; ++ds) {
        LDS_BAR();
#pragma unroll
        for (int q = 0; q < 4; ++q) *(LAS u32x4*)(sV + dR + q * RD) = pf[q];
        if (ds < 7 || dir == 0) { const u16* src = ds < 7 ? (dir ? rbase1 : rbase0) + (ds + 1) * 32 : rbase1;
#pragma unroll
          for (int q = 0; q < 4; ++q) pf[q] = *(const u32x4*)(src + q * RQ); }
        LDS_BAR();
        const bf16x8 a = scale_frag(frag_row(sQ, 528, wid * 16, ds * 32, lane), xi);
#pragma unroll

#define FR_(n) frag_row(sV, 80, (n) * 16, 0, lane)
        SWEEP(32, 6, FR_, a, acc);
#undef FR_
      }
    }
#undef kbase
#undef vbase
#undef rbase0
#undef rbase1
#pragma unroll
    for (int r = 0; r < 4; ++r) {
      float s = 0.f;
#pragma unroll
      for (int n = 0; n < 32; ++n) s += acc[n][r];
      const float mu = red16l(s, lane) * (1.f / 512.f); float v = 0.f;
#pragma unroll
      for (int n = 0; n < 32; ++n) { const float d = acc[n][r] - mu; v += d * d; }
      const float rstd = rsqrtf(red16l(v, lane) * (1.f / 512.f) + 1e-6f);
      const size_t row = rowb + i * 128 + tb + r;
#pragma unroll
      for (int n = 0; n < 32; ++n) { const int e = h * 512 + n * 16 + sl; c.y[row * 2048 + e] = f2bf((acc[n][r] - mu) * rstd * c.r_norm_g[e]); }
    }
    LDS_BAR();
  }
}

#define XB_TMO      128
#define XB_XCNT(j)  (256  + 64 * (j))
#define XB_XSUB(j)  (1280 + 64 * (j))
#define XB_XGEN(j)  (2304 + 64 * (j))
#define XB_TOP      3328
#define XB_TOPGEN   3392
#define XCD_BAR_WORDS 3456
#define XB_SPIN_CAP (1u << 18)
__device__ __forceinline__ unsigned xb_ld(unsigned* p)              { return __hip_atomic_load(p, __ATOMIC_RELAXED, __HIP_MEMORY_SCOPE_AGENT); }
__device__ __forceinline__ unsigned xb_add(unsigned* p, unsigned v) { return __hip_atomic_fetch_add(p, v, __ATOMIC_RELAXED, __HIP_MEMORY_SCOPE_AGENT); }
__device__ __forceinline__ unsigned xb_xcc_id() { return (unsigned)__builtin_amdgcn_s_getreg((3 << 11) | 20) & 0xFu; }
#define XB_SPIN(cond, bar) do { unsigned _sp = 0; while (cond) { __builtin_amdgcn_s_sleep(1); \
    if ((++_sp & 255u) == 0u) { if (xb_ld(&(bar)[XB_TMO])) break; if (_sp > XB_SPIN_CAP) { atomicAdd(&(bar)[XB_TMO], 1u); break; } } } } while (0)
struct XcdBarrier { unsigned* bar; unsigned x; volatile LAS unsigned* st; };
__device__ __forceinline__ XcdBarrier xcd_barrier_post(unsigned* bar, volatile LAS unsigned* st) {
    XcdBarrier b; b.bar = bar; b.x = xb_xcc_id(); b.st = st;
    if (threadIdx.x == 0) (void)xb_add(&bar[XB_XCNT(b.x)], 1u);
    return b;
}
__device__ __forceinline__ void xcd_barrier_complete(unsigned* bar, unsigned x, unsigned& nloc, unsigned& nx) {
    const unsigned G = gridDim.x * gridDim.y * gridDim.z;
    unsigned sum, cnt, mine, sp = 0u;
    for (;;) {
        sum = 0u; cnt = 0u; mine = 0u;
#pragma unroll
        for (unsigned j = 0; j < 16; ++j) { const unsigned c = xb_ld(&bar[XB_XCNT(j)]); sum += c; cnt += (c > 0u) ? 1u : 0u; mine = (j == x) ? c : mine; }
        if (sum == G) break;
        __builtin_amdgcn_s_sleep(1);
        if ((++sp & 255u) == 0u) { if (xb_ld(&bar[XB_TMO])) break; if (sp > XB_SPIN_CAP) { atomicAdd(&bar[XB_TMO], 1u); break; } }
    }
    nloc = mine > 0u ? mine : 1u; nx = cnt > 0u ? cnt : 1u;
}
__device__ __forceinline__ void xcd_barrier(const XcdBarrier& b) {
    asm volatile("s_waitcnt vmcnt(0)" ::: "memory");
    __syncthreads();
    if (threadIdx.x == 0) {
        unsigned* bar = b.bar;
        __builtin_amdgcn_s_waitcnt(0);
        unsigned nloc = b.st[0], nx = b.st[1];
        if (nloc == 0u) { xcd_barrier_complete(bar, b.x, nloc, nx); b.st[0] = nloc; b.st[1] = nx; }
        const unsigned old = xb_add(&bar[XB_XSUB(b.x)], 1u);
        const unsigned gen = old / nloc;
        if (old + 1u == (gen + 1u) * nloc) {
            __builtin_amdgcn_fence(__ATOMIC_RELEASE, "agent");
            asm volatile("s_waitcnt vmcnt(0)" ::: "memory");
            const unsigned og = xb_add(&bar[XB_TOP], 1u);
            const unsigned tg = og / nx;
            if (og + 1u == (tg + 1u) * nx) xb_add(&bar[XB_TOPGEN], 1u);
            else XB_SPIN(xb_ld(&bar[XB_TOPGEN]) == tg, bar);
            __builtin_amdgcn_fence(__ATOMIC_ACQUIRE, "agent");
            xb_add(&bar[XB_XGEN(b.x)], 1u);
            asm volatile("s_waitcnt vmcnt(0)" ::: "memory");
        } else {
            XB_SPIN(xb_ld(&bar[XB_XGEN(b.x)]) == gen, bar);
            __builtin_amdgcn_fence(__ATOMIC_ACQUIRE, "agent");
            asm volatile("s_waitcnt vmcnt(0)" ::: "memory");
        }
    }
    __syncthreads();
}

__global__ void __launch_bounds__(512) fwd_megakernel(Params p) {
  extern __shared__ __attribute__((aligned(16))) unsigned char shm[];
  ldsp lds = (ldsp)shm;
  cg::grid_group grid = cg::this_grid();
  volatile LAS unsigned* xst = (volatile LAS unsigned*)(lds + LDS_BYTES - 16);
  if (threadIdx.x == 0) { xst[0] = 0u; xst[1] = 0u; }
  __syncthreads();
  const XcdBarrier xb = xcd_barrier_post(p.c.bar, xst);
#pragma unroll 1
  for (int pi = 0; pi < p.nph; ++pi) {
    const Phase& ph = p.ph[pi];
    switch (ph.type) {
      case PH_INIT:
#ifndef NO_INIT
      phase_init(lds, p.c);
#endif
      break;
      case PH_NORM:
#ifndef NO_NORM
      phase_norm(lds, ph, p.c);
#endif
      break;
      case PH_GEMM:
#ifndef NO_GEMM
      gemm_phase(lds, ph, p.c);
#endif
      break;
      case PH_MCONV:
#ifndef NO_MCONV
      phase_mconv(p.c);
#endif
      break;
      case PH_MA:
#ifndef NO_MA
      phase_ma(lds, p.c);
#endif
      break;
      case PH_MB:
#ifndef NO_MB
      phase_mb(p.c);
#endif
      break;
      case PH_MC:
#ifndef NO_MC
      phase_mc(lds, p.c);
#endif
      break;
      case PH_RA:
#ifndef NO_RA
      phase_ra(lds, ph, p.c);
#endif
      break;
      case PH_RB:
#ifndef NO_RB
      phase_rb(ph, p.c);
#endif
      break;
      case PH_RC:
#ifndef NO_RC
      phase_rc(lds, ph, p.c);
#endif
      break;
      case PH_FINAL: phase_final(p.c); break;
      default: break;
    }
    if (pi == 0) grid.sync(); else xcd_barrier(xb);
  }
}

static void add_phase(Params& P, int type, int M, int N, int K, int i0, int i1, float f0, int pad, const void* A, const void* B, void* O, const void* X) {
  const int reps = (((DUP_TYPES >> type) & 1u) && (type != PH_GEMM || ((DUP_EPIS >> i0) & 1u))) ? 2 : 1;
  for (int rep = 0; rep < reps; ++rep) {
  Phase& ph = P.ph[P.nph++]; ph.type = type; ph.M = M; ph.N = N; ph.K = K; ph.i0 = i0; ph.i1 = i1; ph.f0 = f0; ph.pad = pad; ph.A = A; ph.B = B; ph.O = O; ph.X = X;
  }
}

extern "C" void kernel_launch(void* const* d_in, const int* in_sizes, int n_in, void* d_out, int out_size, void* d_ws, size_t ws_size, hipStream_t stream) {
  static int grid_blocks = 0;
  if (!grid_blocks) {
    int dev = 0, cus = 0, per_cu = 0;
    hipGetDevice(&dev);
    hipDeviceGetAttribute(&cus, hipDeviceAttributeMultiprocessorCount, dev);
    hipFuncSetAttribute((const void*)fwd_megakernel, hipFuncAttributeMaxDynamicSharedMemorySize, LDS_BYTES);
    hipOccupancyMaxActiveBlocksPerMultiprocessor(&per_cu, (const void*)fwd_megakernel, 512, LDS_BYTES);
    if (per_cu < 1) per_cu = 1;
    grid_blocks = cus * per_cu;
  }
  Params P; memset(&P, 0, sizeof(P));
  Ctx& c = P.c;
  c.x = (const float*)d_in[0]; c.c = (const float*)d_in[1]; c.ctx = (const float*)d_in[2]; c.c_ctx = (const float*)d_in[3];
  c.mod_w = (const float*)d_in[4]; c.mod_b = (const float*)d_in[5]; c.norm_g = (const float*)d_in[6]; c.w13 = (const float*)d_in[7]; c.w2 = (const float*)d_in[8];
  c.m_w_in = (const float*)d_in[9]; c.m_gate_b = (const float*)d_in[10]; c.m_conv_w = (const float*)d_in[11]; c.m_norm_g = (const float*)d_in[12]; c.m_w_out = (const float*)d_in[13];
  c.r_w_in = (const float*)d_in[14]; c.r_decay = (const float*)d_in[15]; c.r_norm_g = (const float*)d_in[16]; c.r_w_out = (const float*)d_in[17]; c.final_g = (const float*)d_in[18];
  c.out = (float*)d_out; c.y = (u16*)d_out;
  char* w = (char*)d_ws; size_t off = 0;
  auto take = [&](size_t bytes) { char* r = w + off; off += (bytes + 255) & ~(size_t)255; return r; };
  c.bar = (unsigned*)take((size_t)XCD_BAR_WORDS * 4);
  c.modv = (float*)take((size_t)2 * 5 * 9216 * 4);
  c.rope = (float*)take((size_t)8192 * 128 * 8);
  c.gates = (float*)take((size_t)NT * 32 * 4);
  c.mst_n = (float*)take((size_t)64 * 66 * 64 * 4);
  c.mst_s = (float*)take((size_t)3 * 4224 * 4);
  c.xr = (float*)take((size_t)NT * 1024 * 4);
  c.hb = (u16*)take((size_t)NT * 1024 * 2);
  c.wb = (u16*)take((size_t)(5632 + 2816) * 1024 * 2);
  c.big = (u16*)take((size_t)NT * 3072 * 2 + (size_t)64 * 66 * 8192 * 2);
  c.part = (float*)((char*)c.big + (size_t)NT * 2816 * 2);
  c.part2 = (float*)take((size_t)4 * 1024 * 1024 * 4);
  if (off > ws_size) { fprintf(stderr, "workspace too small: need %zu have %zu\n", off, ws_size); return; }
  u16* hid = c.big;
  for (int l = 0; l < 2; ++l) {
    if (l == 0) add_phase(P, PH_INIT, 0, 0, 0, 0, 0, 0.f, 0, nullptr, nullptr, nullptr, nullptr);
    const float* modl = c.modv + (size_t)l * 5 * 9216;
    add_phase(P, PH_NORM, NT, l == 0 ? 1 : (NSPL << 8), 0, l, 0, 0.5f, 0, nullptr, nullptr, nullptr, c.modv + 8 * 1024);
    add_phase(P, PH_GEMM, NT, 5632, 1024, EPI_SWIGLU, 0, 0.f, 0, c.hb, c.wb, hid, nullptr);
    add_phase(P, PH_GEMM, NT, 1024, 2816, EPI_RESID, SPLITF | (l == 0 ? 2 : 0), 0.5f, 0, hid, c.wb + (size_t)5632 * 1024, c.xr, modl + 2 * 1024);
    if (l == 0) {
      add_phase(P, PH_NORM, NT, NSPL << 8, 0, l, 1, 0.5f, 1, nullptr, nullptr, nullptr, modl + 2 * 1024);
      add_phase(P, PH_GEMM, NT, 3328, 1024, EPI_MLSTM_U, 0, 0.f, 0, c.hb, c.wb, c.big, nullptr);
      add_phase(P, PH_MCONV, 0, 0, 0, 0, 0, 0.f, 0, nullptr, nullptr, nullptr, nullptr);
      add_phase(P, PH_MA, 0, 0, 0, 0, 0, 0.f, 0, nullptr, nullptr, nullptr, nullptr);
      add_phase(P, PH_MB, 0, 0, 0, 0, 0, 0.f, 0, nullptr, nullptr, nullptr, nullptr);
      add_phase(P, PH_MC, 0, 0, 0, 0, 0, 0.f, 0, nullptr, nullptr, nullptr, nullptr);
      add_phase(P, PH_GEMM, NT, 1024, 1024, EPI_RESID, 1 | 4, 1.0f, 0, c.y, c.wb + (size_t)3328 * 1024, c.xr, modl + 5 * 1024);
    } else {
      add_phase(P, PH_NORM, NT, NSPL << 8, 0, l, 1, 0.5f, 2, nullptr, nullptr, nullptr, modl + 2 * 1024);
      for (int hp = 0; hp < 2; ++hp) {
        add_phase(P, PH_GEMM, NT, 2048, 1024, EPI_RET_U, 0, 0.f, 0, c.hb, c.wb + (size_t)hp * 2048 * 1024, c.big, nullptr);
        add_phase(P, PH_RA, 0, 0, 0, hp, 0, 0.f, 0, nullptr, nullptr, nullptr, nullptr);
        add_phase(P, PH_RB, 0, 0, 0, hp, 0, 0.f, 0, nullptr, nullptr, nullptr, nullptr);
        add_phase(P, PH_RC, 0, 0, 0, hp, 0, 0.f, 0, nullptr, nullptr, nullptr, nullptr);
      }
      add_phase(P, PH_GEMM, NL, 2048, 1024, EPI_GATE, 0, 0.f, 0, c.hb, c.wb + (size_t)4096 * 1024, c.y, nullptr);
      add_phase(P, PH_GEMM, NL, 1024, 2048, EPI_RESID, 0, 1.0f, 0, c.y, c.wb + (size_t)6144 * 1024, c.xr, modl + 5 * 1024);
    }
    const int M2 = l == 1 ? NL : NT;
    add_phase(P, PH_NORM, M2, l == 0 ? ((4 << 8) | 2) : 0, 1, l, 2, 1.0f, 0, nullptr, nullptr, nullptr, modl + 5 * 1024);
    add_phase(P, PH_GEMM, M2, 5632, 1024, EPI_SWIGLU, 0, 0.f, 0, c.hb, c.wb, hid, nullptr);
    add_phase(P, PH_GEMM, M2, 1024, 2816, EPI_RESID, l == 0 ? SPLITF : 0, 0.5f, 0, hid, c.wb + (size_t)5632 * 1024, c.xr, modl + 8 * 1024);
  }
#ifdef EXTRA_NOPS
  for (int q = 0; q < EXTRA_NOPS; ++q) add_phase(P, PH_NOP, 0, 0, 0, 0, 0, 0.f, 0, nullptr, nullptr, nullptr, nullptr);
#endif
  add_phase(P, PH_FINAL, 0, 0, 0, 0, 0, 0.f, 0, nullptr, nullptr, nullptr, nullptr);
  hipMemsetAsync(c.bar, 0, (size_t)XCD_BAR_WORDS * 4, stream);
  void* args[] = {&P};
  hipError_t e = hipLaunchCooperativeKernel((const void*)fwd_megakernel, dim3(grid_blocks), dim3(512), args, LDS_BYTES, stream);
  if (e != hipSuccess) fprintf(stderr, "cooperative launch failed: %s (grid %d)\n", hipGetErrorString(e), grid_blocks);
}
```

Baseline: 5.226 ms.

## Retile retention output phase into 2x2 wave grid and use scalar wave ids

```diff
diff --git a/kernel.hip b/kernel.hip
--- a/kernel.hip
+++ b/kernel.hip
@@ -224,9 +224,9 @@
   }
 }
 
-__device__ __forceinline__ void gemm_phase(ldsp lds, const Phase& ph, const Ctx& c) {
+__device__ __forceinline__ void gemm_phase(int wv, ldsp lds, const Phase& ph, const Ctx& c) {
   using namespace pg8;
-  int tid = threadIdx.x; asm volatile("" : "+v"(tid)); const int wid = __builtin_amdgcn_readfirstlane(tid >> 6), lane = tid & 63, wr = wid >> 2, wc = wid & 3, fr = lane & 15, fq = lane >> 4;
+  int wvo = wv; asm volatile("" : "+s"(wvo)); int lno; asm volatile("v_mbcnt_lo_u32_b32 %0, -1, 0\n\tv_mbcnt_hi_u32_b32 %0, -1, %0" : "=v"(lno)); int tid = (wvo << 6) | lno; const int wid = __builtin_amdgcn_readfirstlane(tid >> 6), lane = tid & 63, wr = wid >> 2, wc = wid & 3, fr = lane & 15, fq = lane >> 4;
   const int K = ph.K;
   StaticOrder S; S.init(ph.M, ph.N, ph.K, ph.i1 & 1, gridDim.x, blockIdx.x);
   unsigned voffA[2];
@@ -310,8 +310,8 @@
   PG8_BAR;
 }
 
-__device__ void phase_init(ldsp lds, const Ctx& c) {
-  int tid = threadIdx.x; asm volatile("" : "+v"(tid)); const int wid = tid >> 6, lane = tid & 63;
+__device__ void phase_init(int wv, ldsp lds, const Ctx& c) {
+  int wvo = wv; asm volatile("" : "+s"(wvo)); int lno; asm volatile("v_mbcnt_lo_u32_b32 %0, -1, 0\n\tv_mbcnt_hi_u32_b32 %0, -1, %0" : "=v"(lno)); int tid = (wvo << 6) | lno; const int wid = tid >> 6, lane = tid & 63;
   LAS float* sc = (LAS float*)lds;
   LAS float* red = (LAS float*)(lds + 20480);
   for (int i = tid; i < 5120; i += 512) { const int s = i >> 10, k = i & 1023; const float v = s < 4 ? c.c[s * 1024 + k] : c.c_ctx[k]; sc[i] = siluf(v); }
@@ -367,13 +367,13 @@
   if (col < d.nvalid) { const float* p = d.src + (size_t)(d.k0 + kk) * d.ld + col; v0 = *(const float4*)p; v1 = *(const float4*)(p + (size_t)32 * d.ld); }
 }
 
-__device__ void phase_norm(ldsp lds, const Phase& ph, const Ctx& c) {
-  int tid = threadIdx.x; asm volatile("" : "+v"(tid)); const int wid = tid >> 6, lane = tid & 63;
+__device__ void phase_norm(int wv, ldsp lds, const Phase& ph, const Ctx& c) {
+  int wvo = wv; asm volatile("" : "+s"(wvo)); int lno; asm volatile("v_mbcnt_lo_u32_b32 %0, -1, 0\n\tv_mbcnt_hi_u32_b32 %0, -1, %0" : "=v"(lno)); int tid = (wvo << 6) | lno; const int wid = tid >> 6, lane = tid & 63;
   const int l = ph.i0, j = ph.i1, kind = ph.pad;
   {
     const int ntile = kind == 0 ? 2112 : (kind == 1 ? 1088 : 2048);
     LAS float* tile = (LAS float*)lds;
-    TileD d; float4 p0, p1; int it = blockIdx.x;
+    TileD d; float4 p0, p1; int it = blockIdx.x; asm volatile("" : "+s"(it));
     if (it < ntile) { tile_desc(c, kind, l, ph.K, it, d); tile_load(d, tid, p0, p1); }
 #pragma unroll 1
     for (; it < ntile; it += gridDim.x) {
@@ -432,8 +432,8 @@
   }
 }
 
-__device__ void phase_final(const Ctx& c) {
-  int tid = threadIdx.x; asm volatile("" : "+v"(tid)); const int wid = tid >> 6, lane = tid & 63;
+__device__ void phase_final(int wv, const Ctx& c) {
+  int wvo = wv; asm volatile("" : "+s"(wvo)); int lno; asm volatile("v_mbcnt_lo_u32_b32 %0, -1, 0\n\tv_mbcnt_hi_u32_b32 %0, -1, %0" : "=v"(lno)); int tid = (wvo << 6) | lno; const int wid = tid >> 6, lane = tid & 63;
   for (int row = blockIdx.x * 8 + wid; row < NL; row += gridDim.x * 8) {
     const float4* xp = (const float4*)(c.xr + (size_t)row * 1024);
     float4 v[4]; float ss = 0.f;
@@ -455,9 +455,9 @@
   const int j = dir ? 65 - cs : cs - 2; return b * 8192 + j * 128;
 }
 
-__device__ void phase_mconv(const Ctx& c) {
+__device__ void phase_mconv(int wv, const Ctx& c) {
   const u16* pre = c.big; const float* cw = c.m_conv_w;
-  int tid = threadIdx.x; asm volatile("" : "+v"(tid)); const size_t gt = (size_t)blockIdx.x * 512 + tid, gs = (size_t)gridDim.x * 512;
+  int wvo = wv; asm volatile("" : "+s"(wvo)); int lno; asm volatile("v_mbcnt_lo_u32_b32 %0, -1, 0\n\tv_mbcnt_hi_u32_b32 %0, -1, %0" : "=v"(lno)); int tid = (wvo << 6) | lno; const size_t gt = (size_t)blockIdx.x * 512 + tid, gs = (size_t)gridDim.x * 512;
   for (size_t i = gt; i < (size_t)NT * 128; i += gs) {
     const int r = (int)(i >> 7), cg = (int)(i & 127) * 8;
     int pos, len; if (r < NL) { pos = r & 8191; len = 8192; } else { pos = (r - NL) & 255; len = 256; }
@@ -481,8 +481,8 @@
   }
 }
 
-__device__ void phase_ma(ldsp lds, const Ctx& c) {
-  int tid = threadIdx.x; asm volatile("" : "+v"(tid)); const int wid = tid >> 6, lane = tid & 63;
+__device__ void phase_ma(int wv, ldsp lds, const Ctx& c) {
+  int wvo = wv; asm volatile("" : "+s"(wvo)); int lno; asm volatile("v_mbcnt_lo_u32_b32 %0, -1, 0\n\tv_mbcnt_hi_u32_b32 %0, -1, %0" : "=v"(lno)); int tid = (wvo << 6) | lno; const int wid = tid >> 6, lane = tid & 63;
   ldsp sK = lds; ldsp sV = lds + 128 * 144; LAS float* sf = (LAS float*)(lds + 128 * 144 + 128 * 272);
   const u16* pre = c.big; u16* mc = c.big + MPRE_ELEMS;
   for (int item = blockIdx.x; item < 2 * 4 * 8 * 65; item += gridDim.x) {
@@ -542,8 +542,8 @@
   }
 }
 
-__device__ void phase_mb(const Ctx& c) {
-  int tid = threadIdx.x; asm volatile("" : "+v"(tid));
+__device__ void phase_mb(int wv, const Ctx& c) {
+  int wvo = wv; asm volatile("" : "+s"(wvo)); int lno; asm volatile("v_mbcnt_lo_u32_b32 %0, -1, 0\n\tv_mbcnt_hi_u32_b32 %0, -1, %0" : "=v"(lno)); int tid = (wvo << 6) | lno;
   u16* mc = c.big + MPRE_ELEMS;
   for (int item = blockIdx.x; item < 64 * 8; item += gridDim.x) {
     const int sq = item >> 3, slab = item & 7;
@@ -570,8 +570,8 @@
   }
 }
 
-__device__ void phase_mc(ldsp lds, const Ctx& c) {
-  int tid = threadIdx.x; asm volatile("" : "+v"(tid)); const int wid = tid >> 6, lane = tid & 63;
+__device__ void phase_mc(int wv, ldsp lds, const Ctx& c) {
+  int wvo = wv; asm volatile("" : "+s"(wvo)); int lno; asm volatile("v_mbcnt_lo_u32_b32 %0, -1, 0\n\tv_mbcnt_hi_u32_b32 %0, -1, %0" : "=v"(lno)); int tid = (wvo << 6) | lno; const int wid = tid >> 6, lane = tid & 63;
   ldsp sQ = lds, sK = lds + 18432, sV = lds + 36864, sP = lds + 71680, sC0 = lds + 106496, sC1 = lds + 124928;
   LAS float* sf = (LAS float*)(lds + 143360);
   const u16* pre = c.big; const u16* mc = c.big + MPRE_ELEMS;
@@ -709,8 +709,8 @@
 #define RUQ_ELEMS ((size_t)NT * 2048)
 __device__ __forceinline__ float ret_lg(const Ctx& c, int dir, int h) { return logsig(c.r_decay[dir * 4 + h]); }
 
-__device__ void phase_ra(ldsp lds, const Phase& ph, const Ctx& c) {
-  int tid = threadIdx.x; asm volatile("" : "+v"(tid)); const int wid = tid >> 6, lane = tid & 63;
+__device__ void phase_ra(int wv, ldsp lds, const Phase& ph, const Ctx& c) {
+  int wvo = wv; asm volatile("" : "+s"(wvo)); int lno; asm volatile("v_mbcnt_lo_u32_b32 %0, -1, 0\n\tv_mbcnt_hi_u32_b32 %0, -1, %0" : "=v"(lno)); int tid = (wvo << 6) | lno; const int wid = tid >> 6, lane = tid & 63;
   ldsp sV = lds; ldsp sK = lds + 64 * 272;
   const u16* uq = c.big; u16* rst = c.big + RUQ_ELEMS; const int hp = ph.i0;
   for (int item = blockIdx.x; item < 1024; item += gridDim.x) {
@@ -768,8 +768,8 @@
   }
 }
 
-__device__ void phase_rb(const Phase& ph, const Ctx& c) {
-  int tid = threadIdx.x; asm volatile("" : "+v"(tid)); u16* rst = c.big + RUQ_ELEMS; const int hp = ph.i0;
+__device__ void phase_rb(int wv, const Phase& ph, const Ctx& c) {
+  int wvo = wv; asm volatile("" : "+s"(wvo)); int lno; asm volatile("v_mbcnt_lo_u32_b32 %0, -1, 0\n\tv_mbcnt_hi_u32_b32 %0, -1, %0" : "=v"(lno)); int tid = (wvo << 6) | lno; u16* rst = c.big + RUQ_ELEMS; const int hp = ph.i0;
   for (int item = blockIdx.x; item < 16 * 32; item += gridDim.x) {
     const int sq = item >> 5, slab = item & 31; const int hl = sq & 1, dir = sq >> 3;
     const float g512 = __expf(512.f * ret_lg(c, dir, hp * 2 + hl));
@@ -798,11 +798,15 @@
   return r;
 }
 
-__device__ void phase_rc(ldsp lds, const Phase& ph, const Ctx& c) {
-  int tid = threadIdx.x; asm volatile("" : "+v"(tid)); const int wid = tid >> 6, lane = tid & 63;
+#define SWEEP2(NT, DEPTH, FRAG, A0, A1, ACC, OFF1) do { bf16x8 bq_[DEPTH]; \
+    _Pragma("unroll") for (int n_ = 0; n_ < DEPTH; ++n_) bq_[n_] = FRAG(n_); __builtin_amdgcn_sched_barrier(0); \
+    _Pragma("unroll") for (int n_ = 0; n_ < NT; ++n_) { const bf16x8 cur_ = bq_[n_ % DEPTH]; if (n_ + DEPTH < NT) bq_[n_ % DEPTH] = FRAG(n_ + DEPTH); \
+      ACC[n_] = MFMA16(A0, cur_, ACC[n_]); ACC[OFF1 + n_] = MFMA16(A1, cur_, ACC[OFF1 + n_]); __builtin_amdgcn_sched_barrier(0); } } while (0)
+__device__ void phase_rc(int wv, ldsp lds, const Phase& ph, const Ctx& c) {
   ldsp sQ = lds, sKP = lds + 67584, sV = lds + 102400;
   const u16* uq = c.big; const u16* rst = c.big + RUQ_ELEMS; const int hp = ph.i0;
   for (int item = blockIdx.x; item < 512; item += gridDim.x) {
+    int wvo = wv; asm volatile("" : "+s"(wvo)); int lno; asm volatile("v_mbcnt_lo_u32_b32 %0, -1, 0\n\tv_mbcnt_hi_u32_b32 %0, -1, %0" : "=v"(lno)); int tid = (wvo << 6) | lno; const int wid = tid >> 6, lane = tid & 63;
     const int i = item & 3, Jo = (item >> 2) & 15, hl = (item >> 6) & 1, b = item >> 7;
     const int h = hp * 2 + hl; const float lgf = ret_lg(c, 0, h), lgb = ret_lg(c, 1, h);
     const int rowb = b * 8192 + Jo * 512;
@@ -826,7 +830,7 @@
     f32x4 acc[32];
 #pragma unroll
     for (int n = 0; n < 32; ++n) acc[n] = (f32x4){0.f, 0.f, 0.f, 0.f};
-    const int tb = wid * 16 + 4 * (lane >> 4), sl = lane & 15;
+    const int mg = wid >> 1, ng = wid & 1, lq = lane >> 4, sl = lane & 15;
 #pragma unroll 1
     for (int j = 0; j < 4; ++j) {
       f32x4 accS[8];
@@ -842,17 +846,21 @@
           for (int q = 0; q < 4; ++q) pf[q] = *(const u32x4*)(src + q * qs); }
         LDS_BAR();
 #pragma unroll
-        for (int k0 = 0; k0 < 128; k0 += 32) { const bf16x8 a = frag_row(sQ, 528, wid * 16, dh * 128 + k0, lane);
-#pragma unroll
-          for (int n = 0; n < 8; ++n) { const bf16x8 bb = frag_row(sKP, 272, n * 16, k0, lane); accS[n] = MFMA16(a, bb, accS[n]); } }
+        for (int k0 = 0; k0 < 128; k0 += 32) { const bf16x8 a0 = frag_row(sQ, 528, mg * 32, dh * 128 + k0, lane), a1 = frag_row(sQ, 528, mg * 32 + 16, dh * 128 + k0, lane);
+#define FR_(n) frag_row(sKP, 272, ng * 64 + (n) * 16, k0, lane)
+          SWEEP2(4, 2, FR_, a0, a1, accS, 4);
+#undef FR_
+        }
       }
       LDS_BAR();
 #pragma unroll
-      for (int n = 0; n < 8; ++n) { const int os = j * 128 + n * 16 + sl;
-#pragma unroll
-        for (int r = 0; r < 4; ++r) { const int t = tb + r; const int df = i * 128 + t - os;
-          float w = 0.f; if (df >= 0) w += __expf(lgf * (float)df); if (df <= 0) w += __expf(-lgb * (float)df);
-          *(LAS u16*)(sKP + t * 272 + (n * 16 + sl) * 2) = f2bf(accS[n][r] * w); } }
+      for (int mi = 0; mi < 2; ++mi)
+#pragma unroll
+        for (int n = 0; n < 4; ++n) { const int sc = ng * 64 + n * 16 + sl; const int os = j * 128 + sc;
+#pragma unroll
+          for (int r = 0; r < 4; ++r) { const int t = mg * 32 + mi * 16 + 4 * lq + r; const int df = i * 128 + t - os;
+            float w = 0.f; if (df >= 0) w += __expf(lgf * (float)df); if (df <= 0) w += __expf(-lgb * (float)df);
+            *(LAS u16*)(sKP + t * 272 + sc * 2) = f2bf(accS[mi * 4 + n][r] * w); } }
 #pragma unroll 1
       for (int s4 = 0; s4 < 4; ++s4) {
         LDS_BAR();
@@ -862,18 +870,17 @@
 #pragma unroll
           for (int q = 0; q < 4; ++q) pf[q] = *(const u32x4*)(src + q * qs); }
         LDS_BAR();
-        const bf16x8 a = frag_row(sKP, 272, wid * 16, s4 * 32, lane);
-#pragma unroll
-
-#define FR_(n) frag_tr(sV, 1040, (n) * 16, 0, lane)
-        SWEEP(32, 6, FR_, a, acc);
+        const bf16x8 a0 = frag_row(sKP, 272, mg * 32, s4 * 32, lane), a1 = frag_row(sKP, 272, mg * 32 + 16, s4 * 32, lane);
+#define FR_(n) frag_tr(sV, 1040, ng * 256 + (n) * 16, 0, lane)
+        SWEEP2(16, 2, FR_, a0, a1, acc, 16);
 #undef FR_
       }
     }
 #pragma unroll 1
     for (int dir = 0; dir < 2; ++dir) {
-      const int off = i * 128 + wid * 16 + sl;
-      const float xi = dir ? __expf(lgb * (float)(512 - off)) : __expf(lgf * (float)(off + 1));
+      const int off = i * 128 + mg * 32 + sl;
+      const float xi0 = dir ? __expf(lgb * (float)(512 - off)) : __expf(lgf * (float)(off + 1));
+      const float xi1 = dir ? __expf(lgb * (float)(496 - off)) : __expf(lgf * (float)(off + 17));
 #pragma unroll 1
       for (int ds = 0; ds < 8; ++ds) {
         LDS_BAR();
@@ -883,11 +890,9 @@
 #pragma unroll
           for (int q = 0; q < 4; ++q) pf[q] = *(const u32x4*)(src + q * RQ); }
         LDS_BAR();
-        const bf16x8 a = scale_frag(frag_row(sQ, 528, wid * 16, ds * 32, lane), xi);
-#pragma unroll
-
-#define FR_(n) frag_row(sV, 80, (n) * 16, 0, lane)
-        SWEEP(32, 6, FR_, a, acc);
+        const bf16x8 a0 = scale_frag(frag_row(sQ, 528, mg * 32, ds * 32, lane), xi0), a1 = scale_frag(frag_row(sQ, 528, mg * 32 + 16, ds * 32, lane), xi1);
+#define FR_(n) frag_row(sV, 80, ng * 256 + (n) * 16, 0, lane)
+        SWEEP2(16, 2, FR_, a0, a1, acc, 16);
 #undef FR_
       }
     }
@@ -895,19 +900,34 @@
 #undef vbase
 #undef rbase0
 #undef rbase1
-#pragma unroll
-    for (int r = 0; r < 4; ++r) {
-      float s = 0.f;
-#pragma unroll
-      for (int n = 0; n < 32; ++n) s += acc[n][r];
-      const float mu = red16l(s, lane) * (1.f / 512.f); float v = 0.f;
-#pragma unroll
-      for (int n = 0; n < 32; ++n) { const float d = acc[n][r] - mu; v += d * d; }
-      const float rstd = rsqrtf(red16l(v, lane) * (1.f / 512.f) + 1e-6f);
-      const size_t row = rowb + i * 128 + tb + r;
-#pragma unroll
-      for (int n = 0; n < 32; ++n) { const int e = h * 512 + n * 16 + sl; c.y[row * 2048 + e] = f2bf((acc[n][r] - mu) * rstd * c.r_norm_g[e]); }
-    }
+    LDS_BAR();
+    LAS float* sst = (LAS float*)sKP;
+#pragma unroll
+    for (int mi = 0; mi < 2; ++mi)
+#pragma unroll
+      for (int r = 0; r < 4; ++r) { float sm = 0.f;
+#pragma unroll
+        for (int n = 0; n < 16; ++n) sm += acc[mi * 16 + n][r];
+        sm = red16l(sm, lane);
+        if (sl == 0) sst[ng * 128 + mg * 32 + mi * 16 + 4 * lq + r] = sm; }
+    LDS_BAR();
+#pragma unroll
+    for (int mi = 0; mi < 2; ++mi)
+#pragma unroll
+      for (int r = 0; r < 4; ++r) { const int t = mg * 32 + mi * 16 + 4 * lq + r; const float mu = (sst[t] + sst[128 + t]) * (1.f / 512.f); float v = 0.f;
+#pragma unroll
+        for (int n = 0; n < 16; ++n) { const float d = acc[mi * 16 + n][r] - mu; v += d * d; }
+        v = red16l(v, lane);
+        if (sl == 0) sst[256 + ng * 128 + t] = v; }
+    LDS_BAR();
+#pragma unroll
+    for (int mi = 0; mi < 2; ++mi)
+#pragma unroll
+      for (int r = 0; r < 4; ++r) { const int t = mg * 32 + mi * 16 + 4 * lq + r; const float mu = (sst[t] + sst[128 + t]) * (1.f / 512.f);
+        const float rstd = rsqrtf((sst[256 + t] + sst[384 + t]) * (1.f / 512.f) + 1e-6f);
+        const size_t row = rowb + i * 128 + t;
+#pragma unroll
+        for (int n = 0; n < 16; ++n) { const int e = h * 512 + ng * 256 + n * 16 + sl; c.y[row * 2048 + e] = f2bf((acc[mi * 16 + n][r] - mu) * rstd * c.r_norm_g[e]); } }
     LDS_BAR();
   }
 }
@@ -944,10 +964,11 @@
     }
     nloc = mine > 0u ? mine : 1u; nx = cnt > 0u ? cnt : 1u;
 }
-__device__ __forceinline__ void xcd_barrier(const XcdBarrier& b) {
+__device__ __forceinline__ void xcd_barrier(const XcdBarrier& b, int wv) {
     asm volatile("s_waitcnt vmcnt(0)" ::: "memory");
     __syncthreads();
-    if (threadIdx.x == 0) {
+    int lno; asm volatile("v_mbcnt_lo_u32_b32 %0, -1, 0\n\tv_mbcnt_hi_u32_b32 %0, -1, %0" : "=v"(lno));
+    if (wv == 0 && lno == 0) {
         unsigned* bar = b.bar;
         __builtin_amdgcn_s_waitcnt(0);
         unsigned nloc = b.st[0], nx = b.st[1];
@@ -977,6 +998,7 @@
   extern __shared__ __attribute__((aligned(16))) unsigned char shm[];
   ldsp lds = (ldsp)shm;
   cg::grid_group grid = cg::this_grid();
+  const int wv = __builtin_amdgcn_readfirstlane((int)(threadIdx.x >> 6));
   volatile LAS unsigned* xst = (volatile LAS unsigned*)(lds + LDS_BYTES - 16);
   if (threadIdx.x == 0) { xst[0] = 0u; xst[1] = 0u; }
   __syncthreads();
@@ -987,58 +1009,58 @@
     switch (ph.type) {
       case PH_INIT:
 #ifndef NO_INIT
-      phase_init(lds, p.c);
+      phase_init(wv, lds, p.c);
 #endif
       break;
       case PH_NORM:
 #ifndef NO_NORM
-      phase_norm(lds, ph, p.c);
+      phase_norm(wv, lds, ph, p.c);
 #endif
       break;
       case PH_GEMM:
 #ifndef NO_GEMM
-      gemm_phase(lds, ph, p.c);
+      gemm_phase(wv, lds, ph, p.c);
 #endif
       break;
       case PH_MCONV:
 #ifndef NO_MCONV
-      phase_mconv(p.c);
+      phase_mconv(wv, p.c);
 #endif
       break;
       case PH_MA:
 #ifndef NO_MA
-      phase_ma(lds, p.c);
+      phase_ma(wv, lds, p.c);
 #endif
       break;
       case PH_MB:
 #ifndef NO_MB
-      phase_mb(p.c);
+      phase_mb(wv, p.c);
 #endif
       break;
       case PH_MC:
 #ifndef NO_MC
-      phase_mc(lds, p.c);
+      phase_mc(wv, lds, p.c);
 #endif
       break;
       case PH_RA:
 #ifndef NO_RA
-      phase_ra(lds, ph, p.c);
+      phase_ra(wv, lds, ph, p.c);
 #endif
       break;
       case PH_RB:
 #ifndef NO_RB
-      phase_rb(ph, p.c);
+      phase_rb(wv, ph, p.c);
 #endif
       break;
       case PH_RC:
 #ifndef NO_RC
-      phase_rc(lds, ph, p.c);
+      phase_rc(wv, lds, ph, p.c);
 #endif
       break;
-      case PH_FINAL: phase_final(p.c); break;
+      case PH_FINAL: phase_final(wv, p.c); break;
       default: break;
     }
-    if (pi == 0) grid.sync(); else xcd_barrier(xb);
+    if (pi == 0) grid.sync(); else xcd_barrier(xb, wv);
   }
 }
 
```

After: 5.144 ms. About the same (-1.6%).
